# Optimization experiments

Measured on AMD Instinct MI355X. Metric: run time of the kernel, lower is better.

Reference implementation:

```python
"""Hybrid decoder trunk of DEPTH=2 residual layers over all positions.

layer 0 (even): one combined input projection partitioned into
  A: Mamba-2 SSD head group (causal depthwise conv on x/B/C, grouped B/C,
     chunked state-space-duality scan, SiLU(z) gate + grouped RMSNorm)
  B: chunked causal gMLP spatial-gating head group (u * (W_s v + b), W_s a
     lower-triangular 128x128 position-mixing matrix per channel group) with a
     SiLU gate path
  outputs concatenated -> one output projection.
layer 1 (odd): differential attention (two softmax maps, lambda-weighted
  difference, per-head RMSNorm) with a SiLU gate path -> output projection.
Pre-RMSNorm before each layer, plain residual adds, final RMSNorm.

Input  x: (BATCH, SEQ, D_MODEL) float32
Output  : (BATCH, SEQ, D_MODEL)
"""
import math
import jax, jax.numpy as jnp
from jax import lax
import numpy as np

D_MODEL = 2048
BATCH = 4
SEQ = 2048
DEPTH = 2

EXPAND = 2
MIX_WIDTH = EXPAND * D_MODEL
SSD_WIDTH = MIX_WIDTH // 2
SSD_HEAD_DIM = 64
SSD_HEADS = SSD_WIDTH // SSD_HEAD_DIM
SSD_GROUPS = 8
SSD_STATE = 128
SSD_CONV = 4
SSD_CHUNK = 128
SSD_CONV_DIM = SSD_WIDTH + 2 * SSD_GROUPS * SSD_STATE
SGU_WIDTH = MIX_WIDTH - SSD_WIDTH
SGU_CHUNK = 128
SGU_GROUPS = 16
SGU_GROUP_DIM = SGU_WIDTH // SGU_GROUPS
EVEN_SPLITS = (SSD_WIDTH, SSD_CONV_DIM, SSD_HEADS, SGU_WIDTH, SGU_WIDTH, SGU_WIDTH)
EVEN_IN = sum(EVEN_SPLITS)
DIFF_HEADS = 16
DIFF_HEAD_DIM = 128
DIFF_V_DIM = 2 * DIFF_HEAD_DIM
DIFF_WIDTH = DIFF_HEADS * DIFF_V_DIM
ODD_IN = 4 * DIFF_WIDTH
Q_BLOCK = 128
EPS = 1e-6
N_EVEN = (DEPTH + 1) // 2
N_ODD = DEPTH // 2


def rmsnorm(x, w):
    xf = x.astype(jnp.float32)
    y = xf * lax.rsqrt(jnp.mean(xf * xf, axis=-1, keepdims=True) + EPS)
    return (y * w.astype(jnp.float32)).astype(x.dtype)


def layernorm(x, w, b):
    xf = x.astype(jnp.float32)
    mu = jnp.mean(xf, axis=-1, keepdims=True)
    xc = xf - mu
    y = xc * lax.rsqrt(jnp.mean(xc * xc, axis=-1, keepdims=True) + EPS)
    return (y * w.astype(jnp.float32) + b.astype(jnp.float32)).astype(x.dtype)


def causal_depthwise_conv(x, w, b):
    K, C = w.shape
    y = lax.conv_general_dilated(x, w[:, None, :].astype(x.dtype), window_strides=(1,),
                                 padding=[(K - 1, 0)], dimension_numbers=('NWC', 'WIO', 'NWC'),
                                 feature_group_count=C)
    return y + b.astype(x.dtype)


def ssd_chunked(x, dt, a, bmat, cmat, d_skip):
    Bsz, S, H, P = x.shape
    G, N = bmat.shape[2], bmat.shape[3]
    R = H // G
    L = SSD_CHUNK
    nc = S // L
    xd = (x * dt[..., None].astype(x.dtype)).reshape(Bsz, nc, L, G, R, P)
    da = (dt.astype(jnp.float32) * a).reshape(Bsz, nc, L, G, R)
    da = jnp.moveaxis(da, 2, -1)
    cs = jnp.cumsum(da, axis=-1)
    bc = bmat.reshape(Bsz, nc, L, G, N)
    cc = cmat.reshape(Bsz, nc, L, G, N)
    causal = jnp.tril(jnp.ones((L, L), dtype=bool))
    seg = cs[..., :, None] - cs[..., None, :]
    decay = jnp.where(causal, jnp.exp(jnp.where(causal, seg, 0.0)), 0.0)
    cb = jnp.einsum('bclgn,bcsgn->bcgls', cc, bc)
    y_diag = jnp.einsum('bcgls,bcgrls,bcsgrp->bclgrp', cb, decay, xd)
    decay_to_end = jnp.exp(cs[..., -1:] - cs)
    states = jnp.einsum('bclgn,bcgrl,bclgrp->bcgrpn', bc, decay_to_end, xd).astype(jnp.float32)
    chunk_decay = jnp.exp(cs[..., -1])

    def step(h, inp):
        st, dec = inp
        return h * dec[..., None, None] + st, h

    h0 = jnp.zeros((Bsz, G, R, P, N), jnp.float32)
    _, prev = lax.scan(step, h0, (jnp.moveaxis(states, 1, 0), jnp.moveaxis(chunk_decay, 1, 0)))
    prev = jnp.moveaxis(prev, 0, 1)
    y_off = jnp.einsum('bclgn,bcgrpn,bcgrl->bclgrp', cc, prev, jnp.exp(cs))
    y = (y_diag + y_off).reshape(Bsz, S, H, P).astype(x.dtype)
    return y + x * d_skip[:, None].astype(x.dtype)


def even_mixer(h, w_in, conv_w, conv_b, dt_bias, a_log, d_skip, ssd_norm_w,
               sgu_ln_w, sgu_ln_b, sgu_ws, sgu_b, w_out):
    Bsz, S, _ = h.shape
    proj = h @ w_in
    z_a, xbc, dt_raw, z_b, u, v = jnp.split(proj, [int(c) for c in np.cumsum(EVEN_SPLITS)[:-1]], axis=-1)
    xbc = jax.nn.silu(causal_depthwise_conv(xbc, conv_w, conv_b))
    xs, bm, cm = jnp.split(xbc, [SSD_WIDTH, SSD_WIDTH + SSD_GROUPS * SSD_STATE], axis=-1)
    dt = jax.nn.softplus(dt_raw.astype(jnp.float32) + dt_bias.astype(jnp.float32))
    a = -jnp.exp(a_log.astype(jnp.float32))
    y = ssd_chunked(xs.reshape(Bsz, S, SSD_HEADS, SSD_HEAD_DIM), dt, a,
                    bm.reshape(Bsz, S, SSD_GROUPS, SSD_STATE),
                    cm.reshape(Bsz, S, SSD_GROUPS, SSD_STATE), d_skip)
    y = y.reshape(Bsz, S, SSD_WIDTH) * jax.nn.silu(z_a)
    y_a = rmsnorm(y.reshape(Bsz, S, SSD_GROUPS, SSD_WIDTH // SSD_GROUPS),
                  ssd_norm_w.reshape(SSD_GROUPS, -1)).reshape(Bsz, S, SSD_WIDTH)
    u = jax.nn.gelu(u)
    v = layernorm(jax.nn.gelu(v), sgu_ln_w, sgu_ln_b)
    nc = S // SGU_CHUNK
    vg = v.reshape(Bsz, nc, SGU_CHUNK, SGU_GROUPS, SGU_GROUP_DIM)
    ws = sgu_ws * jnp.tril(jnp.ones((SGU_CHUNK, SGU_CHUNK), sgu_ws.dtype))
    mixed = jnp.einsum('gts,bnsgc->bntgc', ws, vg) + sgu_b.T[:, :, None]
    y_b = u * mixed.reshape(Bsz, S, SGU_WIDTH) * jax.nn.silu(z_b)
    return jnp.concatenate([y_a, y_b], axis=-1) @ w_out


def odd_mixer(h, w_in, lam_q1, lam_k1, lam_q2, lam_k2, subln_w, w_out, lambda_init):
    Bsz, S, _ = h.shape
    proj = h @ w_in
    q, k, v, g = jnp.split(proj, 4, axis=-1)
    q = q.reshape(Bsz, S, DIFF_HEADS, 2, DIFF_HEAD_DIM).transpose(0, 2, 3, 1, 4)
    k = k.reshape(Bsz, S, DIFF_HEADS, 2, DIFF_HEAD_DIM).transpose(0, 2, 3, 1, 4)
    v = v.reshape(Bsz, S, DIFF_HEADS, DIFF_V_DIM).transpose(0, 2, 1, 3)
    lam = (jnp.exp(jnp.sum(lam_q1.astype(jnp.float32) * lam_k1.astype(jnp.float32)))
           - jnp.exp(jnp.sum(lam_q2.astype(jnp.float32) * lam_k2.astype(jnp.float32)))
           + lambda_init)
    scale = DIFF_HEAD_DIM ** -0.5
    outs = []
    for i in range(S // Q_BLOCK):
        end = (i + 1) * Q_BLOCK
        qb = q[:, :, :, i * Q_BLOCK:end]
        kb = k[:, :, :, :end]
        s = jnp.einsum('bhjqd,bhjkd->bhjqk', qb, kb).astype(jnp.float32) * scale
        qpos = i * Q_BLOCK + jnp.arange(Q_BLOCK)
        kpos = jnp.arange(end)
        s = jnp.where(kpos[None, :] <= qpos[:, None], s, -jnp.inf)
        p = jax.nn.softmax(s, axis=-1)
        attn = p[:, :, 0] - lam * p[:, :, 1]
        outs.append(jnp.einsum('bhqk,bhkd->bhqd', attn.astype(v.dtype), v[:, :, :end]))
    o = jnp.concatenate(outs, axis=2)
    o = rmsnorm(o, subln_w) * (1.0 - lambda_init)
    o = o.transpose(0, 2, 1, 3).reshape(Bsz, S, DIFF_WIDTH) * jax.nn.silu(g)
    return o @ w_out


def setup_inputs(seed: int = 0) -> dict:
    key = jax.random.key(seed)
    ks = jax.random.split(key, 24)
    f32 = jnp.float32
    nrm = lambda k, shape, s: jax.random.normal(k, shape, f32) * s
    dt0 = jnp.exp(jax.random.uniform(ks[5], (N_EVEN, SSD_HEADS), f32, math.log(1e-3), math.log(1e-1)))
    return {
        "x": nrm(ks[0], (BATCH, SEQ, D_MODEL), 1.0),
        "norm_w": 1.0 + nrm(ks[1], (DEPTH, D_MODEL), 0.02),
        "even_w_in": nrm(ks[2], (N_EVEN, D_MODEL, EVEN_IN), D_MODEL ** -0.5),
        "even_conv_w": nrm(ks[3], (N_EVEN, SSD_CONV, SSD_CONV_DIM), SSD_CONV ** -0.5),
        "even_conv_b": nrm(ks[4], (N_EVEN, SSD_CONV_DIM), 0.02),
        "even_dt_bias": dt0 + jnp.log(-jnp.expm1(-dt0)),
        "even_a_log": jnp.log(jax.random.uniform(ks[6], (N_EVEN, SSD_HEADS), f32, 1.0, 16.0)),
        "even_d_skip": 1.0 + nrm(ks[7], (N_EVEN, SSD_HEADS), 0.02),
        "even_ssd_norm_w": 1.0 + nrm(ks[8], (N_EVEN, SSD_WIDTH), 0.02),
        "even_sgu_ln_w": 1.0 + nrm(ks[9], (N_EVEN, SGU_WIDTH), 0.02),
        "even_sgu_ln_b": nrm(ks[10], (N_EVEN, SGU_WIDTH), 0.02),
        "even_sgu_ws": nrm(ks[11], (N_EVEN, SGU_GROUPS, SGU_CHUNK, SGU_CHUNK), SGU_CHUNK ** -0.5),
        "even_sgu_b": 1.0 + nrm(ks[12], (N_EVEN, SGU_GROUPS, SGU_CHUNK), 0.02),
        "even_w_out": nrm(ks[13], (N_EVEN, MIX_WIDTH, D_MODEL), MIX_WIDTH ** -0.5),
        "odd_w_in": nrm(ks[14], (N_ODD, D_MODEL, ODD_IN), D_MODEL ** -0.5),
        "odd_lam_q1": nrm(ks[15], (N_ODD, DIFF_HEAD_DIM), 0.1),
        "odd_lam_k1": nrm(ks[16], (N_ODD, DIFF_HEAD_DIM), 0.1),
        "odd_lam_q2": nrm(ks[17], (N_ODD, DIFF_HEAD_DIM), 0.1),
        "odd_lam_k2": nrm(ks[18], (N_ODD, DIFF_HEAD_DIM), 0.1),
        "odd_subln_w": 1.0 + nrm(ks[19], (N_ODD, DIFF_V_DIM), 0.02),
        "odd_w_out": nrm(ks[20], (N_ODD, DIFF_WIDTH, D_MODEL), DIFF_WIDTH ** -0.5),
        "final_norm_w": 1.0 + nrm(ks[21], (D_MODEL,), 0.02),
    }


def reference(x, norm_w, even_w_in, even_conv_w, even_conv_b, even_dt_bias, even_a_log,
              even_d_skip, even_ssd_norm_w, even_sgu_ln_w, even_sgu_ln_b, even_sgu_ws,
              even_sgu_b, even_w_out, odd_w_in, odd_lam_q1, odd_lam_k1, odd_lam_q2,
              odd_lam_k2, odd_subln_w, odd_w_out, final_norm_w):
    h = x
    for layer in range(DEPTH):
        hn = rmsnorm(h, norm_w[layer])
        i = layer // 2
        if layer % 2 == 0:
            h = h + even_mixer(hn, even_w_in[i], even_conv_w[i], even_conv_b[i], even_dt_bias[i],
                               even_a_log[i], even_d_skip[i], even_ssd_norm_w[i],
                               even_sgu_ln_w[i], even_sgu_ln_b[i], even_sgu_ws[i],
                               even_sgu_b[i], even_w_out[i])
        else:
            lambda_init = 0.8 - 0.6 * math.exp(-0.3 * layer)
            h = h + odd_mixer(hn, odd_w_in[i], odd_lam_q1[i], odd_lam_k1[i], odd_lam_q2[i],
                              odd_lam_k2[i], odd_subln_w[i], odd_w_out[i], lambda_init)
    return rmsnorm(h, final_norm_w)
```

## Files before the change

### kernel.hip

```cpp
#include <hip/hip_runtime.h>
#include <cstdio>
#include <cstdint>

namespace pg8 {
#define PG8_LAS __attribute__((address_space(3)))
typedef unsigned short bf16_t;
typedef short bf16x8 __attribute__((ext_vector_type(8)));
typedef float f32x4 __attribute__((ext_vector_type(4)));
typedef unsigned u32x4 __attribute__((ext_vector_type(4)));
constexpr int BM = 256, BK = 64, HALF = 128, HTB = HALF * BK * 2  , STAGE_BYTES = 8 * HTB, NXCD = 8, WGM = 8;

__host__ __device__ __forceinline__ int lds_byte(int r, int c) { const int st = (r >> 4) * 2 + (c >> 5), rr = r & 15, cc = c & 31, ob = rr * 64 + cc * 2; return st * 1024 + (ob ^ (((ob >> 9) & 1) << 5)); }
__host__ __device__ __forceinline__ void stage_rc(int b, int& R, int& C) { const int st = b / 1024, sb = b % 1024, swz = sb ^ (((sb >> 9) & 1) << 5); R = (st >> 1) * 16 + swz / 64; C = (st & 1) * 32 + (swz % 64) / 2; }
__host__ __device__ __forceinline__ int perm32(int rho) { const int n = rho >> 4, i = rho & 15; return 8 * (i >> 2) + 4 * n + (i & 3); }

struct Unit { int pm, pn; };
struct Gemm { const bf16_t* A; const bf16_t* Bt; int M, N, K; };

struct StaticOrder {
    int nM, nN, nwg, G, c;
    __host__ __device__ void init(int M, int N, int G_, int c_) { nM = M / BM; nN = N / BM; nwg = nM * nN; G = G_; c = c_; }
    __host__ __device__ bool next(int i, Unit& u) const {
        const long L = (long)i * G + c; if (L >= nwg) return false;
        int wgid = (int)L; { const int q = nwg / NXCD, r = nwg % NXCD, xcd = wgid % NXCD, off = wgid / NXCD; wgid = (xcd < r ? xcd * (q + 1) : r * (q + 1) + (xcd - r) * q) + off; }
        const int nig = WGM * nN, gid = wgid / nig, fm = gid * WGM, gsz = (nM - fm) < WGM ? (nM - fm) : WGM;
        u.pm = fm + ((wgid % nig) % gsz); u.pn = (wgid % nig) / gsz; return true;
    }
    __device__ __forceinline__ void a_ready(const Unit&) const {}
    __device__ __forceinline__ void done(const Unit&) const {}
};

__device__ __forceinline__ unsigned cvt_pk_bf16(float lo, float hi) { unsigned r; asm volatile("v_cvt_pk_bf16_f32 %0, %1, %2" : "=v"(r) : "v"(lo), "v"(hi)); return r; }

constexpr float RMS_EPS = 1e-6f;
template <int NP> struct EpiRowScaleBf16 {
    static constexpr bool PERM = true, AFTER_DRAIN = false;
    bf16_t* O; int ldc; const float* rs;
    __device__ __forceinline__ void operator()(const f32x4 (&acc)[2][2][4][2], const Unit& u, int wr, int wc, int fr, int fq) const {
        const int row0 = u.pm * BM + wr * 64 + fr, col0 = u.pn * BM + wc * 32 + 8 * fq;
#pragma unroll
        for (int ai = 0; ai < 2; ++ai)
#pragma unroll
            for (int m = 0; m < 4; ++m) {
                const int row = row0 + ai * HALF + m * 16;
                float sc;
                if (NP == 1) sc = rs[row];
                else { const f32x4 a = *(const f32x4*)(rs + (size_t)row * 8), b = *(const f32x4*)(rs + (size_t)row * 8 + 4);
                       sc = rsqrtf((((a[0] + a[1]) + (a[2] + a[3])) + ((b[0] + b[1]) + (b[2] + b[3]))) * (1.0f / 2048.0f) + RMS_EPS); }
                bf16_t* rowp = O + (size_t)row * ldc + col0;
#pragma unroll
                for (int bj = 0; bj < 2; ++bj) { const f32x4 v0 = acc[ai][bj][m][0] * sc, v1 = acc[ai][bj][m][1] * sc;
                    u32x4 w; w.x = cvt_pk_bf16(v0[0], v0[1]); w.y = cvt_pk_bf16(v0[2], v0[3]); w.z = cvt_pk_bf16(v1[0], v1[1]); w.w = cvt_pk_bf16(v1[2], v1[3]);
                    *(u32x4*)(rowp + bj * HALF) = w; }
            }
    }
};
template <bool WBF> struct EpiResid {
    static constexpr bool PERM = false, AFTER_DRAIN = true;
    const float* base; float* out; bf16_t* hb; float* ssqp; int ldc;
    __device__ __forceinline__ void fused(f32x4 (&acc)[2][2][4][2], const Unit& u, int wr, int wc, int fr, int fq, PG8_LAS unsigned char* lds, int wid, int lane) const {
        typedef unsigned u32x2v __attribute__((ext_vector_type(2)));
        PG8_LAS float* P = (PG8_LAS float*)lds;
        const int col0 = u.pn * BM + wc * 32 + 4 * fq;
#pragma unroll
        for (int ai = 0; ai < 2; ++ai)
#pragma unroll
            for (int m = 0; m < 4; ++m) {
                const int r = ai * HALF + wr * 64 + m * 16 + fr; const size_t off = (size_t)(u.pm * BM + r) * ldc + col0; float ss = 0.f;
#pragma unroll
                for (int bj = 0; bj < 2; ++bj)
#pragma unroll
                    for (int n = 0; n < 2; ++n) {
                        const f32x4 bs = *(const f32x4*)(base + off + bj * HALF + n * 16); const f32x4 h = bs + acc[ai][bj][m][n];
                        *(f32x4*)(out + off + bj * HALF + n * 16) = h;
                        if (WBF) { u32x2v w; w.x = cvt_pk_bf16(h[0], h[1]); w.y = cvt_pk_bf16(h[2], h[3]); *(u32x2v*)(hb + off + bj * HALF + n * 16) = w; }
                        ss += (h[0] * h[0] + h[1] * h[1]) + (h[2] * h[2] + h[3] * h[3]); }
                ss += __shfl_xor(ss, 16); ss += __shfl_xor(ss, 32);
                if (fq == 0) P[r * 4 + wc] = ss;
                if (m & 1) asm volatile("" ::: "memory");
            }
        asm volatile("s_waitcnt lgkmcnt(0)" ::: "memory"); __builtin_amdgcn_s_barrier(); asm volatile("" ::: "memory");
        const int tid = wid * 64 + lane;
        if (tid < 256) { const f32x4 p = *(const PG8_LAS f32x4*)(P + tid * 4); ssqp[(size_t)(u.pm * BM + tid) * 8 + u.pn] = (p[0] + p[1]) + (p[2] + p[3]); }
    }
};
template <class Epi, class Sched, bool ALIGN_EPI = false, bool SP2 = false>
__device__ __forceinline__ void gemm_phase(PG8_LAS unsigned char* lds, const Gemm g, const Sched& S, const Epi& E) {
    const int tid = threadIdx.x, wid = __builtin_amdgcn_readfirstlane(tid >> 6), lane = tid & 63, wr = wid >> 2, wc = wid & 3, fr = lane & 15, fq = lane >> 4;
    const int K = g.K, nt = K / BK;
    unsigned voffA[2], voffB[2];
#pragma unroll
    for (int i = 0; i < 2; ++i) { int R, C; stage_rc(tid * 16 + i * 8192, R, C); const int Rb = Epi::PERM ? ((R & ~31) + perm32(R & 31)) : R;
        voffA[i] = (unsigned)(R * K + C) * 2u; voffB[i] = (unsigned)(Rb * K + C) * 2u; }
    const size_t kstep = (size_t)(BK * 2);
    const size_t hstep = (size_t)HALF * K * 2;
    const size_t tstep = 2 * hstep;
    const unsigned ldsw = (unsigned)wid * 1024u;
    const int aoff = lds_byte(wr * 64 + fr, fq * 8), boff = lds_byte(wc * 32 + fr, fq * 8);
#define PG8_SA(b, h) (((b) * 2 + (h)) * HTB)
#define PG8_SB(b, h) ((4 + (b) * 2 + (h)) * HTB)
#define PG8_STAGE(bufoff, gbase, voff) do { _Pragma("unroll") for (int _i = 0; _i < 2; ++_i) \
        __builtin_amdgcn_global_load_lds((const unsigned*)((const char*)(gbase) + (voff)[_i]), (PG8_LAS unsigned*)(lds + (bufoff) + ldsw + _i * 8192), 16, 0, 0); } while (0)
#define PG8_LDA(dst, b, h) do { _Pragma("unroll") for (int m = 0; m < 4; ++m) _Pragma("unroll") for (int k = 0; k < 2; ++k) dst[m][k] = *(const PG8_LAS bf16x8*)(lds + PG8_SA(b, h) + aoff + m * 2048 + k * 1024); } while (0)
#define PG8_LDB(dst, b, h) do { _Pragma("unroll") for (int n = 0; n < 2; ++n) _Pragma("unroll") for (int k = 0; k < 2; ++k) dst[n][k] = *(const PG8_LAS bf16x8*)(lds + PG8_SB(b, h) + boff + n * 2048 + k * 1024); } while (0)
#define PG8_MMA(ai, bj, At, Bt) do { __builtin_amdgcn_s_setprio(1); _Pragma("unroll") for (int m = 0; m < 4; ++m) _Pragma("unroll") for (int n = 0; n < 2; ++n) _Pragma("unroll") for (int k = 0; k < 2; ++k) \
        acc[ai][bj][m][n] = __builtin_amdgcn_mfma_f32_16x16x32_bf16(Bt[n][k], At[m][k], acc[ai][bj][m][n], 0, 0, 0); __builtin_amdgcn_s_setprio(0); } while (0)
#define PG8_WAIT_V(n) asm volatile("s_waitcnt vmcnt(" #n ")" ::: "memory")
#define PG8_WAIT_L(n) asm volatile("s_waitcnt lgkmcnt(" #n ")" ::: "memory")
#define PG8_BAR __builtin_amdgcn_s_barrier()
#define PG8_SCHED __builtin_amdgcn_sched_barrier(0)
    Unit cur, nxt; int ui = 0;
    if (!S.next(0, cur)) return;
    f32x4 acc[2][2][4][2];
#pragma unroll
    for (int a = 0; a < 2; ++a)
#pragma unroll
        for (int b = 0; b < 2; ++b)
#pragma unroll
            for (int m = 0; m < 4; ++m)
#pragma unroll
                for (int n = 0; n < 2; ++n) acc[a][b][m][n] = (f32x4){0.f, 0.f, 0.f, 0.f};
    bf16x8 At[4][2], B0[2][2], B1[2][2];
    const char* cA = (const char*)g.A + (size_t)cur.pm * tstep; const char* cB = (const char*)g.Bt + (size_t)cur.pn * tstep;
    S.a_ready(cur);
    if constexpr (SP2) {
        PG8_STAGE(PG8_SB(0, 0), cB, voffB); PG8_STAGE(PG8_SB(0, 1), cB + hstep, voffB); PG8_STAGE(PG8_SA(0, 0), cA, voffA); PG8_STAGE(PG8_SA(0, 1), cA + hstep, voffA);
        if (wr == 1) PG8_BAR;
        PG8_WAIT_V(2); PG8_BAR;
        PG8_STAGE(PG8_SB(1, 0), cB + kstep, voffB); PG8_STAGE(PG8_SA(1, 0), cA + kstep, voffA); PG8_STAGE(PG8_SB(1, 1), cB + hstep + kstep, voffB);
        PG8_WAIT_V(6); PG8_BAR;
    } else {
        PG8_STAGE(PG8_SB(0, 0), cB, voffB); PG8_STAGE(PG8_SA(0, 0), cA, voffA); PG8_STAGE(PG8_SB(0, 1), cB + hstep, voffB); PG8_STAGE(PG8_SA(0, 1), cA + hstep, voffA);
        if (wr == 1) PG8_BAR;
        PG8_WAIT_V(4); PG8_BAR;
        PG8_STAGE(PG8_SB(1, 0), cB + kstep, voffB); PG8_STAGE(PG8_SA(1, 0), cA + kstep, voffA); PG8_STAGE(PG8_SB(1, 1), cB + hstep + kstep, voffB);
        PG8_WAIT_V(6); PG8_BAR;
    }
    for (;;) {
        const bool has_next = S.next(ui + 1, nxt);
        const char* nA = has_next ? (const char*)g.A + (size_t)nxt.pm * tstep : cA; const char* nB = has_next ? (const char*)g.Bt + (size_t)nxt.pn * tstep : cB;
        for (int t = 0; t < nt; t += 2) {
            const bool last = (t == nt - 2);
            const char* a1 = cA + (size_t)(t + 1) * kstep;
            const char* a2 = last ? nA : cA + (size_t)(t + 2) * kstep; const char* b2 = last ? nB : cB + (size_t)(t + 2) * kstep;
            const char* a3 = a2 + kstep; const char* b3 = b2 + kstep;
            if (last && has_next) S.a_ready(nxt);
            if constexpr (SP2) {
            PG8_LDB(B0, 0, 0); PG8_LDB(B1, 0, 1); PG8_SCHED; PG8_LDA(At, 0, 0); PG8_STAGE(PG8_SA(1, 1), a1 + hstep, voffA);
            PG8_WAIT_V(8); PG8_WAIT_L(0); PG8_BAR; PG8_MMA(0, 0, At, B0); PG8_MMA(0, 1, At, B1); PG8_BAR; PG8_SCHED;
            PG8_LDA(At, 0, 1); PG8_STAGE(PG8_SB(0, 0), b2, voffB); PG8_STAGE(PG8_SB(0, 1), b2 + hstep, voffB); PG8_STAGE(PG8_SA(0, 0), a2, voffA);
            PG8_WAIT_V(8); PG8_WAIT_L(0); PG8_BAR; PG8_MMA(1, 0, At, B0); PG8_MMA(1, 1, At, B1); PG8_BAR; PG8_SCHED;
            PG8_LDB(B0, 1, 0); PG8_LDB(B1, 1, 1); PG8_SCHED; PG8_LDA(At, 1, 0); PG8_STAGE(PG8_SA(0, 1), a2 + hstep, voffA);
            PG8_WAIT_V(8); PG8_WAIT_L(0); PG8_BAR; PG8_MMA(0, 0, At, B0); PG8_MMA(0, 1, At, B1); PG8_BAR; PG8_SCHED;
            PG8_LDA(At, 1, 1); PG8_STAGE(PG8_SB(1, 0), b3, voffB); PG8_STAGE(PG8_SB(1, 1), b3 + hstep, voffB); PG8_STAGE(PG8_SA(1, 0), a3, voffA);
            PG8_WAIT_V(8); PG8_WAIT_L(0); PG8_BAR; PG8_MMA(1, 0, At, B0); PG8_MMA(1, 1, At, B1); PG8_BAR; PG8_SCHED;
            } else {
            PG8_LDB(B0, 0, 0); PG8_SCHED; PG8_LDA(At, 0, 0); PG8_STAGE(PG8_SA(1, 1), a1 + hstep, voffA);
            PG8_WAIT_L(8); PG8_BAR; PG8_WAIT_L(0); PG8_MMA(0, 0, At, B0); PG8_BAR; PG8_SCHED;
            PG8_LDB(B1, 0, 1); PG8_STAGE(PG8_SB(0, 0), b2, voffB);
            PG8_BAR; PG8_WAIT_L(0); PG8_MMA(0, 1, At, B1); PG8_BAR;
            PG8_LDA(At, 0, 1); PG8_STAGE(PG8_SA(0, 0), a2, voffA);
            PG8_BAR; PG8_WAIT_L(0); PG8_MMA(1, 0, At, B0); PG8_BAR; PG8_SCHED;
            PG8_STAGE(PG8_SB(0, 1), b2 + hstep, voffB);
            PG8_WAIT_V(6); PG8_BAR; PG8_MMA(1, 1, At, B1); PG8_BAR;
            PG8_LDB(B0, 1, 0); PG8_SCHED; PG8_LDA(At, 1, 0); PG8_STAGE(PG8_SA(0, 1), a2 + hstep, voffA);
            PG8_WAIT_L(8); PG8_BAR; PG8_WAIT_L(0); PG8_MMA(0, 0, At, B0); PG8_BAR; PG8_SCHED;
            PG8_LDB(B1, 1, 1); PG8_STAGE(PG8_SB(1, 0), b3, voffB);
            PG8_BAR; PG8_WAIT_L(0); PG8_MMA(0, 1, At, B1); PG8_BAR;
            PG8_LDA(At, 1, 1); PG8_STAGE(PG8_SA(1, 0), a3, voffA);
            PG8_BAR; PG8_WAIT_L(0); PG8_MMA(1, 0, At, B0); PG8_BAR; PG8_SCHED;
            PG8_STAGE(PG8_SB(1, 1), b3 + hstep, voffB);
            PG8_WAIT_V(6); PG8_BAR; PG8_MMA(1, 1, At, B1); PG8_BAR;
            }
        }
        if constexpr (ALIGN_EPI) { if (wr == 0) PG8_BAR; }
        if constexpr (!Epi::AFTER_DRAIN) { E(acc, cur, wr, wc, fr, fq); S.done(cur); }
        if (!has_next) break;
#pragma unroll
        for (int a = 0; a < 2; ++a)
#pragma unroll
            for (int b = 0; b < 2; ++b)
#pragma unroll
                for (int m = 0; m < 4; ++m)
#pragma unroll
                    for (int n = 0; n < 2; ++n) acc[a][b][m][n] = (f32x4){0.f, 0.f, 0.f, 0.f};
        cur = nxt; cA = nA; cB = nB; ++ui;
        if constexpr (ALIGN_EPI) { if (wr == 1) PG8_BAR; }
    }
    PG8_WAIT_V(0);
    if constexpr (!ALIGN_EPI) { if (wr == 0) PG8_BAR; }
    PG8_BAR;
    if constexpr (Epi::AFTER_DRAIN) { E.fused(acc, cur, wr, wc, fr, fq, lds, wid, lane); S.done(cur); }
#undef PG8_SA
#undef PG8_SB
#undef PG8_STAGE
#undef PG8_LDA
#undef PG8_LDB
#undef PG8_MMA
#undef PG8_WAIT_V
#undef PG8_WAIT_L
#undef PG8_BAR
#undef PG8_SCHED
}

}

constexpr int NB = 4, S = 2048, M = NB * S, D = 2048;
constexpr int EVEN_IN = 12320, N1 = 12288;
constexpr int C_ZA = 0, C_XBC = 2048, C_ZB = 6144, C_U = 8192, C_V = 10240;
constexpr int XBC_W = 4096;
constexpr int ODD_IN = 16384, MIXW = 4096;
constexpr float EPS = 1e-6f;
constexpr float LAMBDA_INIT = 0.35550906759096924f;

constexpr size_t MiB = 1u << 20;
constexpr size_t WS_CTL = 0, CTL_ZERO_BYTES = 1 * MiB;
constexpr size_t WS_WIN0 = 1 * MiB;
constexpr size_t WS_WOUT0 = 49 * MiB;
constexpr size_t WS_WIN1 = 65 * MiB;
constexpr size_t WS_WOUT1 = 129 * MiB;
constexpr size_t WS_XB = 145 * MiB;
constexpr size_t WS_PROJ0 = 177 * MiB;
constexpr size_t WS_STATES = 369 * MiB;
constexpr size_t WS_YCAT = 433 * MiB;
constexpr size_t WS_DT = 497 * MiB;
constexpr size_t WS_RSTD0 = 498 * MiB;
constexpr size_t WS_SGU_MU = WS_RSTD0 + 128 * 1024;
constexpr size_t WS_SGU_RS = WS_SGU_MU + 64 * 1024;
constexpr size_t WS_SSQ1 = WS_RSTD0 + 256 * 1024;
constexpr size_t WS_SSQ2 = WS_RSTD0 + 512 * 1024;
constexpr size_t WS_CDEC = WS_RSTD0 + 768 * 1024;
constexpr size_t WS_END = 499 * MiB;
constexpr int CW_BAR = 4096;

#define GAS __attribute__((address_space(1)))
#define LAS __attribute__((address_space(3)))
typedef unsigned short bf16;
typedef unsigned v4u __attribute__((ext_vector_type(4)));
typedef unsigned v2u __attribute__((ext_vector_type(2)));
typedef float f32x4 __attribute__((ext_vector_type(4)));
typedef float f32x16 __attribute__((ext_vector_type(16)));
typedef short bf16x8 __attribute__((ext_vector_type(8)));
#define LDS_WAIT() asm volatile("s_waitcnt lgkmcnt(0)" ::: "memory")
#define VM_WAIT() asm volatile("s_waitcnt vmcnt(0)" ::: "memory")
__device__ __forceinline__ unsigned pk2(float lo, float hi) { return pg8::cvt_pk_bf16(lo, hi); }
__device__ __forceinline__ float bf2f(bf16 v) { return __uint_as_float(((unsigned)v) << 16); }
__device__ __forceinline__ bf16 f2bf(float f) { unsigned u = __float_as_uint(f); return (bf16)((u + 0x7fffu + ((u >> 16) & 1u)) >> 16); }
__device__ __forceinline__ float sigmoidf_(float v) { return 1.f / (1.f + __expf(-v)); }
__device__ __forceinline__ float siluf_(float v) { return v * sigmoidf_(v); }
__device__ __forceinline__ float geluf_(float v) { const float c = 0.7978845608028654f; float t = tanhf(c * (v + 0.044715f * v * v * v)); return 0.5f * v * (1.f + t); }
__device__ __forceinline__ float softplusf_(float v) { return v > 20.f ? v : log1pf(__expf(v)); }
__device__ __forceinline__ float wave_sum(float v) {
#pragma unroll
    for (int o = 1; o < 64; o <<= 1) v += __shfl_xor(v, o);
    return v;
}

#define XB_TMO      128
#define XB_XCNT(j)  (256  + 64 * (j))
#define XB_XSUB(j)  (1280 + 64 * (j))
#define XB_XGEN(j)  (2304 + 64 * (j))
#define XB_TOP      3328
#define XB_TOPGEN   3392
#define XCD_BAR_WORDS 3456
#define XB_SPIN_CAP (1u << 25)

__device__ __forceinline__ unsigned xb_ld(unsigned* p)              { return __hip_atomic_load(p, __ATOMIC_RELAXED, __HIP_MEMORY_SCOPE_AGENT); }
__device__ __forceinline__ unsigned xb_add(unsigned* p, unsigned v) { return __hip_atomic_fetch_add(p, v, __ATOMIC_RELAXED, __HIP_MEMORY_SCOPE_AGENT); }
__device__ __forceinline__ unsigned xb_xcc_id() { return (unsigned)__builtin_amdgcn_s_getreg((3 << 11) | 20) & 0xFu; }
#define XB_SPIN(cond, bar) do { unsigned _sp = 0; while (cond) { __builtin_amdgcn_s_sleep(1); \
    if ((++_sp & 255u) == 0u) { if (xb_ld(&(bar)[XB_TMO])) break; if (_sp > XB_SPIN_CAP) { atomicAdd(&(bar)[XB_TMO], 1u); break; } } } } while (0)

struct XcdBarrier {
    unsigned* bar; unsigned x;
    volatile LAS unsigned* st;
};

__device__ __forceinline__ XcdBarrier xcd_barrier_post(unsigned* bar, volatile LAS unsigned* st) {
    XcdBarrier b; b.bar = bar; b.x = xb_xcc_id(); b.st = st;
    if (threadIdx.x == 0) (void)xb_add(&bar[XB_XCNT(b.x)], 1u);
    return b;
}
__device__ __forceinline__ void xcd_barrier_complete(unsigned* bar, unsigned x, unsigned& nloc, unsigned& nx) {
    const unsigned G = gridDim.x * gridDim.y * gridDim.z;
    unsigned sum, cnt, mine, sp = 0u;
    for (;;) {
        sum = 0u; cnt = 0u; mine = 0u;
#pragma unroll
        for (unsigned j = 0; j < 16; ++j) { const unsigned c = xb_ld(&bar[XB_XCNT(j)]); sum += c; cnt += (c > 0u) ? 1u : 0u; mine = (j == x) ? c : mine; }
        if (sum == G) break;
        __builtin_amdgcn_s_sleep(1);
        if ((++sp & 255u) == 0u) { if (xb_ld(&bar[XB_TMO])) break; if (sp > XB_SPIN_CAP) { atomicAdd(&bar[XB_TMO], 1u); break; } }
    }
    nloc = mine > 0u ? mine : 1u; nx = cnt > 0u ? cnt : 1u;
}

__device__ __forceinline__ void xcd_barrier(const XcdBarrier& b) {
    asm volatile("s_waitcnt vmcnt(0)" ::: "memory");
    __syncthreads();
    if (threadIdx.x == 0) {
        unsigned* bar = b.bar;
        __builtin_amdgcn_s_waitcnt(0);
        unsigned nloc = b.st[0], nx = b.st[1];
        if (nloc == 0u) { xcd_barrier_complete(bar, b.x, nloc, nx); b.st[0] = nloc; b.st[1] = nx; }
        const unsigned old = xb_add(&bar[XB_XSUB(b.x)], 1u);
        const unsigned gen = old / nloc;
        if (old + 1u == (gen + 1u) * nloc) {
            __builtin_amdgcn_fence(__ATOMIC_RELEASE, "agent");
            asm volatile("s_waitcnt vmcnt(0)" ::: "memory");
            const unsigned og = xb_add(&bar[XB_TOP], 1u);
            const unsigned tg = og / nx;
            if (og + 1u == (tg + 1u) * nx) xb_add(&bar[XB_TOPGEN], 1u);
            else XB_SPIN(xb_ld(&bar[XB_TOPGEN]) == tg, bar);
            __builtin_amdgcn_fence(__ATOMIC_ACQUIRE, "agent");
            xb_add(&bar[XB_XGEN(b.x)], 1u);
            asm volatile("s_waitcnt vmcnt(0)" ::: "memory");
        } else {
            XB_SPIN(xb_ld(&bar[XB_XGEN(b.x)]) == gen, bar);
            __builtin_amdgcn_fence(__ATOMIC_ACQUIRE, "agent");
            asm volatile("s_waitcnt vmcnt(0)" ::: "memory");
        }
    }
    __syncthreads();
}


constexpr int NWAVES = 8;
constexpr int LDS_BYTES = 163840;
constexpr int LDSCTL_OFF = LDS_BYTES - 256;
struct Frame {
    LAS unsigned char* lds;
    volatile LAS unsigned* MISC;
    unsigned* ctl;
    int tid, lane, wave, G;
    const float* in[22]; float* out;
    bf16 *Wt_in0, *Wt_out0, *Wt_in1, *Wt_out1, *xb, *proj0, *ycat, *h1b, *qkvg, *ocat;
    float *dt, *rstd0, *ssq1, *ssq2;
};
enum InIdx { I_X = 0, I_NORMW, I_WIN0, I_CONVW, I_CONVB, I_DTB, I_ALOG, I_DSKIP, I_SSDNW, I_LNW, I_LNB, I_SGUWS, I_SGUB, I_WOUT0, I_WIN1, I_LQ1, I_LK1, I_LQ2, I_LK2, I_SUBW, I_WOUT1, I_FW };

__device__ __forceinline__ void p0_transpose_item(const float* W, int ldw, int K, bf16* WT, int nblk, int shift_from, int shift, const float* ksc, LAS float* scr, int item, int lane) {
    const int kb = item / nblk, nb = item % nblk, k0 = 64 * kb, n0 = 32 * nb, ns = n0 + (n0 >= shift_from ? shift : 0);
#pragma unroll 8
    for (int i = 0; i < 32; ++i) { const int kk = 2 * i + (lane >> 5); float v = W[(size_t)(k0 + kk) * ldw + ns + (lane & 31)]; if (ksc) v *= ksc[k0 + kk]; scr[kk * 33 + (lane & 31)] = v; }
    LDS_WAIT(); asm volatile("" ::: "memory");
    const int c = lane & 7;
#pragma unroll
    for (int j = 0; j < 4; ++j) { const int n = (lane >> 3) + 8 * j; const LAS float* s = scr + (8 * c) * 33 + n;
        v4u o; o.x = pk2(s[0 * 33], s[1 * 33]); o.y = pk2(s[2 * 33], s[3 * 33]); o.z = pk2(s[4 * 33], s[5 * 33]); o.w = pk2(s[6 * 33], s[7 * 33]);
        *(GAS v4u*)(WT + (size_t)(n0 + n) * K + k0 + 8 * c) = o; }
    LDS_WAIT(); asm volatile("" ::: "memory");
}
__device__ __forceinline__ void p0_prologue(Frame& F) {
    {
        LAS float* scr = (LAS float*)(F.lds + F.wave * 16384);
        const int gw = (int)blockIdx.x * NWAVES + F.wave, NGW = F.G * NWAVES;
        constexpr int I_A = (D / 64) * (N1 / 32), I_B = (MIXW / 64) * (D / 32), I_C = (D / 64) * (ODD_IN / 32), I_D = I_B;
        constexpr int NITEMS = I_A + I_B + I_C + I_D;
        const float* nw = F.in[I_NORMW];
        for (int it = gw; it < NITEMS; it += NGW) {
            int r = it;
            if (r < I_A) { p0_transpose_item(F.in[I_WIN0], EVEN_IN, D, F.Wt_in0, N1 / 32, 6144, 32, nw, scr, r, F.lane); continue; } r -= I_A;
            if (r < I_B) { p0_transpose_item(F.in[I_WOUT0], D, MIXW, F.Wt_out0, D / 32, 1 << 30, 0, nullptr, scr, r, F.lane); continue; } r -= I_B;
            if (r < I_C) { p0_transpose_item(F.in[I_WIN1], ODD_IN, D, F.Wt_in1, ODD_IN / 32, 1 << 30, 0, nw + D, scr, r, F.lane); continue; } r -= I_C;
            p0_transpose_item(F.in[I_WOUT1], D, MIXW, F.Wt_out1, D / 32, 1 << 30, 0, nullptr, scr, r, F.lane);
        }
    }
    __syncthreads();
    constexpr int TROW = 4112;
    LAS unsigned char* tile = F.lds;
    LAS float* rst = (LAS float*)(F.lds + 32 * TROW);
    const float* x = F.in[I_X]; const float* nw0 = F.in[I_NORMW]; const float* wdt = F.in[I_WIN0] + 6144; const float* dtb = F.in[I_DTB];
    for (int blk = blockIdx.x; blk < M / 32; blk += F.G) {
        for (int i = 0; i < 4; ++i) {
            const int rl = F.wave * 4 + i, row = blk * 32 + rl;
            const GAS f32x4* xr = (const GAS f32x4*)(x + (size_t)row * D) + F.lane;
            f32x4 v[8]; float ss = 0.f;
#pragma unroll
            for (int j = 0; j < 8; ++j) { v[j] = xr[64 * j]; ss += (v[j][0] * v[j][0] + v[j][1] * v[j][1]) + (v[j][2] * v[j][2] + v[j][3] * v[j][3]); }
            ss = wave_sum(ss);
            const float rstd = rsqrtf(ss * (1.0f / D) + EPS);
            if (F.lane == 0) { F.rstd0[row] = rstd; rst[rl] = rstd; }
            GAS v2u* o8 = (GAS v2u*)(F.xb + (size_t)row * D) + F.lane;
#pragma unroll
            for (int j = 0; j < 8; ++j) { v2u w; w.x = pk2(v[j][0], v[j][1]); w.y = pk2(v[j][2], v[j][3]); o8[64 * j] = w; *(LAS v2u*)(tile + rl * TROW + (64 * j + F.lane) * 8) = w; }
        }
        LDS_WAIT(); __syncthreads();
        const int r32 = F.lane & 31, hi = F.lane >> 5;
        f32x16 acc = {};
        for (int ks = 0; ks < 16; ++ks) {
            const int k0 = 256 * F.wave + 16 * ks + 8 * hi;
            const bf16x8 a = *(const LAS bf16x8*)(tile + r32 * TROW + k0 * 2);
            float wv[8];
#pragma unroll
            for (int j = 0; j < 8; ++j) wv[j] = wdt[(size_t)(k0 + j) * EVEN_IN + r32] * nw0[k0 + j];
            v4u bw; bw.x = pk2(wv[0], wv[1]); bw.y = pk2(wv[2], wv[3]); bw.z = pk2(wv[4], wv[5]); bw.w = pk2(wv[6], wv[7]);
            acc = __builtin_amdgcn_mfma_f32_32x32x16_bf16(a, __builtin_bit_cast(bf16x8, bw), acc, 0, 0, 0);
        }
        LDS_WAIT(); __syncthreads();
        LAS float* red = (LAS float*)F.lds;
#pragma unroll
        for (int r = 0; r < 16; ++r) { const int row = (r & 3) + 8 * (r >> 2) + 4 * hi; red[(F.wave * 32 + row) * 33 + r32] = acc[r]; }
        LDS_WAIT(); __syncthreads();
        for (int idx = F.tid; idx < 1024; idx += NWAVES * 64) {
            const int row = idx >> 5, h = idx & 31; float s = 0.f;
#pragma unroll
            for (int w = 0; w < 8; ++w) s += red[(w * 32 + row) * 33 + h];
            F.dt[(size_t)(blk * 32 + row) * 32 + h] = softplusf_(s * rst[row] + dtb[h]);
        }
        LDS_WAIT(); __syncthreads();
    }
}
__device__ __forceinline__ void final_norm(Frame& F) {
    const int gw = (int)blockIdx.x * NWAVES + F.wave, NGW = F.G * NWAVES;
    const GAS f32x4* fw = (const GAS f32x4*)F.in[I_FW] + F.lane;
    for (int row = gw; row < M; row += NGW) {
        GAS f32x4* o = (GAS f32x4*)(F.out + (size_t)row * D) + F.lane;
        const f32x4 a = *(const f32x4*)(F.ssq2 + (size_t)row * 8), b = *(const f32x4*)(F.ssq2 + (size_t)row * 8 + 4);
        const float rs = rsqrtf((((a[0] + a[1]) + (a[2] + a[3])) + ((b[0] + b[1]) + (b[2] + b[3]))) * (1.0f / D) + EPS);
        f32x4 v[8];
#pragma unroll
        for (int j = 0; j < 8; ++j) v[j] = o[64 * j];
#pragma unroll
        for (int j = 0; j < 8; ++j) o[64 * j] = v[j] * rs * fw[64 * j];
    }
}


__device__ __forceinline__ float half_sum256(float v, LAS float* red, int t) {
    v = wave_sum(v);
    __syncthreads();
    if ((t & 63) == 0) red[t >> 6] = v;
    __syncthreads();
    return red[0] + red[1] + red[2] + red[3];
}
__device__ __forceinline__ void ph_ssd_naive(Frame& F, float* y) {
    constexpr int TB = 32;
    const int half = F.tid >> 8, tid = F.tid & 255;
    LAS float* xs_s = (LAS float*)(F.lds + half * 49152); LAS float* B_s = xs_s + TB * 64; LAS float* C_s = B_s + TB * 128; LAS float* dt_s = C_s + TB * 128;
    const bf16* proj0 = F.proj0; const float* conv_w = F.in[I_CONVW]; const float* conv_b = F.in[I_CONVB];
    for (int vb0 = (int)blockIdx.x * 2; vb0 < 128; vb0 += F.G * 2) {
        const int vb = vb0 + half, b = vb >> 5, hd = vb & 31, g = hd >> 2;
        const int p = tid >> 2, nq = tid & 3;
        const float a = -__expf(F.in[I_ALOG][hd]), Dk = F.in[I_DSKIP][hd];
        float h[32];
#pragma unroll
        for (int i = 0; i < 32; ++i) h[i] = 0.f;
        for (int t0 = 0; t0 < S; t0 += TB) {
            for (int idx = tid; idx < TB * 320; idx += 256) {
                const int tt = idx / 320, cc = idx % 320;
                const int ch = cc < 64 ? hd * 64 + cc : (cc < 192 ? 2048 + g * 128 + (cc - 64) : 3072 + g * 128 + (cc - 192));
                const int t = t0 + tt;
                float acc = conv_b[ch];
#pragma unroll
                for (int k = 0; k < 4; ++k) { const int ts = t - 3 + k; if (ts >= 0) acc += conv_w[k * XBC_W + ch] * bf2f(proj0[(size_t)(b * S + ts) * N1 + C_XBC + ch]); }
                const float v = siluf_(acc);
                if (cc < 64) xs_s[tt * 64 + cc] = v; else if (cc < 192) B_s[tt * 128 + cc - 64] = v; else C_s[tt * 128 + cc - 192] = v;
            }
            if (tid < TB) dt_s[tid] = F.dt[(size_t)(b * S + t0 + tid) * 32 + hd];
            __syncthreads();
            for (int tt = 0; tt < TB; ++tt) {
                const float dtv = dt_s[tt], dA = __expf(dtv * a), xv = xs_s[tt * 64 + p], xd = dtv * xv;
                float acc = 0.f;
#pragma unroll
                for (int i = 0; i < 32; ++i) { const int n = i * 4 + nq; h[i] = h[i] * dA + xd * B_s[tt * 128 + n]; acc += C_s[tt * 128 + n] * h[i]; }
                acc += __shfl_xor(acc, 1); acc += __shfl_xor(acc, 2);
                if (nq == 0) y[(size_t)(b * S + t0 + tt) * 2048 + hd * 64 + p] = acc + Dk * xv;
            }
            __syncthreads();
        }
    }
}
__device__ __forceinline__ void ph_sgu_stats_naive(Frame& F, float* mu, float* rs) {
    const int half = F.tid >> 8, t = F.tid & 255;
    LAS float* red = (LAS float*)(F.lds + 131072) + half * 4;
    for (int r0 = (int)blockIdx.x * 2; r0 < M; r0 += F.G * 2) {
        const int r = r0 + half;
        float v[8]; float s = 0.f;
#pragma unroll
        for (int i = 0; i < 8; ++i) { v[i] = geluf_(bf2f(F.proj0[(size_t)r * N1 + C_V + t + 256 * i])); s += v[i]; }
        const float mean = half_sum256(s, red, t) / 2048.f;
        float q = 0.f;
#pragma unroll
        for (int i = 0; i < 8; ++i) { const float d = v[i] - mean; q += d * d; }
        const float var = half_sum256(q, red, t) / 2048.f;
        if (t == 0) { mu[r] = mean; rs[r] = rsqrtf(var + EPS); }
    }
}
__device__ __forceinline__ void ph_ssd_gate_naive(Frame& F, const float* y) {
    const int half = F.tid >> 8, t = F.tid & 255; const float* nw = F.in[I_SSDNW];
    for (int r0 = (int)blockIdx.x * 2; r0 < M; r0 += F.G * 2) {
        const int r = r0 + half;
        float v[8]; float ss = 0.f;
#pragma unroll
        for (int i = 0; i < 8; ++i) { const int ch = t * 8 + i; const float z = bf2f(F.proj0[(size_t)r * N1 + C_ZA + ch]); v[i] = y[(size_t)r * 2048 + ch] * siluf_(z); ss += v[i] * v[i]; }
#pragma unroll
        for (int o = 1; o < 32; o <<= 1) ss += __shfl_xor(ss, o);
        const float rsv = rsqrtf(ss / 256.f + EPS);
#pragma unroll
        for (int i = 0; i < 8; ++i) { const int ch = t * 8 + i; F.ycat[(size_t)r * MIXW + ch] = f2bf(v[i] * rsv * nw[ch]); }
    }
}
__device__ __forceinline__ void ph_sgu_naive(Frame& F, const float* mu, const float* rs) {
    const int half = F.tid >> 8, tid = F.tid & 255;
    LAS float* vln = (LAS float*)(F.lds + half * 32768);
    const float* ln_w = F.in[I_LNW]; const float* ln_b = F.in[I_LNB]; const float* wsg = F.in[I_SGUWS]; const float* sb = F.in[I_SGUB];
    for (int vb0 = (int)blockIdx.x * 2; vb0 < 32 * 64; vb0 += F.G * 2) {
        const int vb = vb0 + half, bx = vb & 31, bn = vb >> 5, g = bx >> 1, hf = bx & 1, row0 = bn * 128;
        for (int idx = tid; idx < 128 * 64; idx += 256) {
            const int s = idx >> 6, c = idx & 63, ch = g * 128 + hf * 64 + c, r = row0 + s;
            const float gv = geluf_(bf2f(F.proj0[(size_t)r * N1 + C_V + ch]));
            vln[s * 64 + c] = (gv - mu[r]) * rs[r] * ln_w[ch] + ln_b[ch];
        }
        __syncthreads();
        const int c = tid & 63, tq = tid >> 6, ch = g * 128 + hf * 64 + c;
        for (int t = tq; t < 128; t += 4) {
            const float* wr = wsg + ((size_t)g * 128 + t) * 128;
            float acc = 0.f;
            for (int s = 0; s <= t; ++s) acc += wr[s] * vln[s * 64 + c];
            acc += sb[g * 128 + t];
            const int r = row0 + t;
            const float u = geluf_(bf2f(F.proj0[(size_t)r * N1 + C_U + ch])), zb = bf2f(F.proj0[(size_t)r * N1 + C_ZB + ch]);
            F.ycat[(size_t)r * MIXW + 2048 + ch] = f2bf(u * acc * siluf_(zb));
        }
        __syncthreads();
    }
}
__device__ __forceinline__ void ph_attn_naive(Frame& F) {
    const int w = F.wave, lane = F.lane;
    LAS float* sc0 = (LAS float*)(F.lds + w * 16384); LAS float* sc1 = sc0 + S;
    const bf16* qkvg = F.qkvg; const float* lq1 = F.in[I_LQ1]; const float* lk1 = F.in[I_LK1]; const float* lq2 = F.in[I_LQ2]; const float* lk2 = F.in[I_LK2]; const float* subw = F.in[I_SUBW];
    float l1 = lq1[lane] * lk1[lane] + lq1[lane + 64] * lk1[lane + 64], l2 = lq2[lane] * lk2[lane] + lq2[lane + 64] * lk2[lane + 64];
    l1 = wave_sum(l1); l2 = wave_sum(l2);
    const float lam = __expf(l1) - __expf(l2) + LAMBDA_INIT;
    const float scale = 0.08838834764831845f;
    for (int vb = (int)blockIdx.x; vb < (S / 8) * 16 * NB; vb += F.G) {
        const int qg = vb % (S / 8), hd = (vb / (S / 8)) & 15, b = vb / ((S / 8) * 16);
        const int q = qg * 8 + w;
        const size_t row = (size_t)b * S + q;
        const unsigned qa = *(const unsigned*)(qkvg + row * ODD_IN + hd * 256 + 2 * lane);
        const unsigned qb = *(const unsigned*)(qkvg + row * ODD_IN + hd * 256 + 128 + 2 * lane);
        const float q1x = __uint_as_float(qa << 16), q1y = __uint_as_float(qa & 0xffff0000u), q2x = __uint_as_float(qb << 16), q2y = __uint_as_float(qb & 0xffff0000u);
        float m0 = -INFINITY, m1 = -INFINITY;
        for (int key = 0; key <= q; ++key) {
            const size_t kr = ((size_t)b * S + key) * ODD_IN + 4096 + hd * 256;
            const unsigned ka = *(const unsigned*)(qkvg + kr + 2 * lane), kb = *(const unsigned*)(qkvg + kr + 128 + 2 * lane);
            float s0 = q1x * __uint_as_float(ka << 16) + q1y * __uint_as_float(ka & 0xffff0000u);
            float s1 = q2x * __uint_as_float(kb << 16) + q2y * __uint_as_float(kb & 0xffff0000u);
            s0 = wave_sum(s0) * scale; s1 = wave_sum(s1) * scale;
            if (lane == 0) { sc0[key] = s0; sc1[key] = s1; }
            m0 = fmaxf(m0, s0); m1 = fmaxf(m1, s1);
        }
        LDS_WAIT();
        float e0 = 0.f, e1 = 0.f;
        for (int key = lane; key <= q; key += 64) { const float p0 = __expf(sc0[key] - m0), p1 = __expf(sc1[key] - m1); sc0[key] = p0; sc1[key] = p1; e0 += p0; e1 += p1; }
        e0 = wave_sum(e0); e1 = wave_sum(e1);
        LDS_WAIT();
        const float i0 = 1.f / e0, i1 = lam / e1;
        float o[4] = {0.f, 0.f, 0.f, 0.f};
        for (int key = 0; key <= q; ++key) {
            const float a = sc0[key] * i0 - sc1[key] * i1;
            const uint2 vv = *(const uint2*)(qkvg + ((size_t)b * S + key) * ODD_IN + 8192 + hd * 256 + 4 * lane);
            o[0] += a * __uint_as_float(vv.x << 16); o[1] += a * __uint_as_float(vv.x & 0xffff0000u);
            o[2] += a * __uint_as_float(vv.y << 16); o[3] += a * __uint_as_float(vv.y & 0xffff0000u);
        }
        float ss = o[0] * o[0] + o[1] * o[1] + o[2] * o[2] + o[3] * o[3];
        ss = wave_sum(ss);
        const float rsv = rsqrtf(ss / 256.f + EPS) * (1.f - LAMBDA_INIT);
#pragma unroll
        for (int i = 0; i < 4; ++i) {
            const int dv = 4 * lane + i;
            const float gt = bf2f(qkvg[row * ODD_IN + 12288 + hd * 256 + dv]);
            F.ocat[row * MIXW + hd * 256 + dv] = f2bf(o[i] * rsv * subw[dv] * siluf_(gt));
        }
        LDS_WAIT();
    }
}


namespace att {
constexpr int STAGE = 65536, KOFF = 16384, VOFF = 32768;
constexpr float CEXP = 0.08838834764831845f * 1.4426950408889634f;
typedef short v4i16_t __attribute__((ext_vector_type(4)));
__device__ __forceinline__ v4i16_t vtr(LAS unsigned char* p) { return __builtin_amdgcn_ds_read_tr16_b64_v4i16((LAS v4i16_t*)p); }
__device__ __forceinline__ float swap_max(float v) { auto rr = __builtin_amdgcn_permlane32_swap(__float_as_uint(v), __float_as_uint(v), false, false); return fmaxf(__uint_as_float(rr[0]), __uint_as_float(rr[1])); }
__device__ __forceinline__ float swap_sum(float v) { auto rr = __builtin_amdgcn_permlane32_swap(__float_as_uint(v), __float_as_uint(v), false, false); return __uint_as_float(rr[0]) + __uint_as_float(rr[1]); }
__device__ __forceinline__ int crow(int r, int hi) { return (r & 3) + 8 * (r >> 2) + 4 * hi; }
}
__device__ __forceinline__ void attn_phase(Frame& F) {
    using namespace att;
    const int w = F.wave, map = w >> 2, sb = w & 3;
    LAS unsigned char* lds = F.lds;
    const bf16* qkvg = F.qkvg;
    const int vcu = ((int)blockIdx.x & 7) * (F.G >> 3) + ((int)blockIdx.x >> 3);
    for (int vu = vcu; vu < 64 * 4; vu += F.G) {
        const int bh = vu >> 2, s4 = vu & 3, b = bh >> 4, h = bh & 15;
        for (int ui = 0; ui < 4; ++ui) {
            const int qb = ui == 0 ? 15 - s4 : (ui == 1 ? 11 - s4 : (ui == 2 ? 4 + s4 : s4));
            const int q0 = qb * 128, NT = (q0 + 128) / 64, rb = q0 / 32 + sb;
            int lane = F.lane; asm volatile("" : "+v"(lane));
            const int r32 = lane & 31, hi = lane >> 5;
            unsigned koff[2];
#pragma unroll
            for (int i = 0; i < 2; ++i) { const int key = 8 * w + 4 * i + (lane >> 4), p = lane & 15, c = p ^ (key & 15); koff[i] = (unsigned)(key * ODD_IN + c * 8); }
            const unsigned voff0 = (unsigned)((lane >> 2) * ODD_IN + 32 * w + 8 * (lane & 3));
            const int kq = 4 * hi + ((lane & 15) >> 2);
            const int kbase = map * KOFF + r32 * 256, kswz = r32 & 15;
            const int vbase = VOFF + kq * 64 + 32 * ((lane >> 4) & 1) + 8 * (lane & 3);
            const bf16* kg = qkvg + (size_t)b * S * ODD_IN + 4096 + h * 256;
            const bf16* vg = qkvg + (size_t)b * S * ODD_IN + 8192 + h * 256;
            bf16x8 qf[8];
            { const bf16* qp = qkvg + ((size_t)b * S + q0 + 32 * sb + r32) * ODD_IN + h * 256 + map * 128 + 8 * hi;
#pragma unroll
              for (int ks = 0; ks < 8; ++ks) qf[ks] = *(const bf16x8*)(qp + 16 * ks); }
            f32x16 O[8];
#pragma unroll
            for (int i = 0; i < 8; ++i) O[i] = (f32x16){};
            float m = -1e30f, l = 0.f;
#define ATT_ISSUE(t, st) do { const size_t _ro = (size_t)(t) * 64 * ODD_IN; \
                _Pragma("unroll") for (int _i = 0; _i < 2; ++_i) { \
                    __builtin_amdgcn_global_load_lds((const unsigned*)(kg + _ro + koff[_i]), (LAS unsigned*)(lds + (st) * STAGE + (2 * w + _i) * 1024), 16, 0, 0); \
                    __builtin_amdgcn_global_load_lds((const unsigned*)(kg + _ro + 128 + koff[_i]), (LAS unsigned*)(lds + (st) * STAGE + KOFF + (2 * w + _i) * 1024), 16, 0, 0); } \
                _Pragma("unroll") for (int _i = 0; _i < 4; ++_i) \
                    __builtin_amdgcn_global_load_lds((const unsigned*)(vg + _ro + voff0 + (size_t)_i * 16 * ODD_IN), (LAS unsigned*)(lds + (st) * STAGE + VOFF + (4 * w + _i) * 1024), 16, 0, 0); } while (0)
            ATT_ISSUE(0, 0);
            for (int t = 0; t < NT; ++t) {
                asm volatile("s_waitcnt vmcnt(0)" ::: "memory"); __syncthreads();
                if (t + 1 < NT) ATT_ISSUE(t + 1, (t + 1) & 1);
                LAS unsigned char* st = lds + (t & 1) * STAGE;
#pragma unroll
                for (int kh = 0; kh < 2; ++kh) {
                    const int hidx = 2 * t + kh;
                    if (hidx <= rb) {
                        f32x16 p = (f32x16){};
#pragma unroll
                        for (int ks = 0; ks < 8; ++ks) {
                            const bf16x8 kf = *(const LAS bf16x8*)(st + kbase + kh * 8192 + (((2 * ks + hi) ^ kswz) << 4));
                            p = __builtin_amdgcn_mfma_f32_32x32x16_bf16(kf, qf[ks], p, 0, 0, 0);
                        }
                        if (hidx == rb) {
#pragma unroll
                            for (int r = 0; r < 16; ++r) if (crow(r, hi) > r32) p[r] = -INFINITY;
                        }
                        float tm = p[0];
#pragma unroll
                        for (int r = 1; r < 16; ++r) tm = fmaxf(tm, p[r]);
                        tm = swap_max(tm);
                        const float mn = fmaxf(m, tm);
                        if (__any(mn > m)) {
                            const float al = __builtin_amdgcn_exp2f((m - mn) * CEXP);
                            l *= al;
#pragma unroll
                            for (int i = 0; i < 8; ++i) O[i] = O[i] * al;
                        }
                        m = mn;
                        const float mc = -mn * CEXP;
                        float ls = 0.f;
#pragma unroll
                        for (int r = 0; r < 16; ++r) { p[r] = __builtin_amdgcn_exp2f(__builtin_fmaf(p[r], CEXP, mc)); ls += p[r]; }
                        l += ls;
                        v4u pw0, pw1;
                        pw0.x = pk2(p[0], p[1]); pw0.y = pk2(p[2], p[3]); pw0.z = pk2(p[4], p[5]); pw0.w = pk2(p[6], p[7]);
                        pw1.x = pk2(p[8], p[9]); pw1.y = pk2(p[10], p[11]); pw1.z = pk2(p[12], p[13]); pw1.w = pk2(p[14], p[15]);
                        const bf16x8 pf0 = __builtin_bit_cast(bf16x8, pw0), pf1 = __builtin_bit_cast(bf16x8, pw1);
#pragma unroll
                        for (int s2 = 0; s2 < 2; ++s2) {
#pragma unroll
                            for (int blk = 0; blk < 8; ++blk) {
                                LAS unsigned char* vp = st + vbase + blk * 4096 + (32 * kh + 16 * s2) * 64;
                                const v4i16_t lo = vtr(vp), hi4 = vtr(vp + 8 * 64);
                                const bf16x8 vf = (bf16x8){lo[0], lo[1], lo[2], lo[3], hi4[0], hi4[1], hi4[2], hi4[3]};
                                O[blk] = __builtin_amdgcn_mfma_f32_32x32x16_bf16(vf, s2 == 0 ? pf0 : pf1, O[blk], 0, 0, 0);
                            }
                        }
                    }
                }
            }
#undef ATT_ISSUE
            const float ltot = swap_sum(l);
            float lam = 1.0f;
            if (map == 1) { const float* lq1 = F.in[I_LQ1]; const float* lk1 = F.in[I_LK1]; const float* lq2 = F.in[I_LQ2]; const float* lk2 = F.in[I_LK2];
                float l1 = lq1[lane] * lk1[lane] + lq1[lane + 64] * lk1[lane + 64], l2 = lq2[lane] * lk2[lane] + lq2[lane + 64] * lk2[lane + 64];
                l1 = wave_sum(l1); l2 = wave_sum(l2); lam = __expf(l1) - __expf(l2) + LAMBDA_INIT; }
            const float inv = lam / ltot;
            LDS_WAIT(); __syncthreads();
            LAS float* X = (LAS float*)(lds + sb * 32768);
            if (map == 1) {
#pragma unroll
                for (int blk = 0; blk < 8; ++blk)
#pragma unroll
                    for (int r = 0; r < 16; ++r) X[(32 * blk + crow(r, hi)) * 32 + r32] = O[blk][r] * inv;
            }
            LDS_WAIT(); __syncthreads();
            if (map == 0) {
                float ss = 0.f;
#pragma unroll
                for (int blk = 0; blk < 8; ++blk)
#pragma unroll
                    for (int r = 0; r < 16; ++r) { const float o = O[blk][r] * inv - X[(32 * blk + crow(r, hi)) * 32 + r32]; O[blk][r] = o; ss += o * o; }
                ss = swap_sum(ss);
                const float rsv = rsqrtf(ss * (1.0f / 256.0f) + EPS) * (1.0f - LAMBDA_INIT);
                LDS_WAIT();
                LAS unsigned char* T = lds + sb * 32768;
#pragma unroll
                for (int blk = 0; blk < 8; ++blk)
#pragma unroll
                    for (int g4 = 0; g4 < 4; ++g4) {
                        v2u pk; pk.x = pk2(O[blk][4 * g4] * rsv, O[blk][4 * g4 + 1] * rsv); pk.y = pk2(O[blk][4 * g4 + 2] * rsv, O[blk][4 * g4 + 3] * rsv);
                        *(LAS v2u*)(T + r32 * 528 + (32 * blk + 8 * g4 + 4 * hi) * 2) = pk;
                    }
                LDS_WAIT();
                const int ch = lane & 31;
                const float* subw = F.in[I_SUBW];
                const f32x4 sw0 = *(const f32x4*)(subw + ch * 8), sw1 = *(const f32x4*)(subw + ch * 8 + 4);
#pragma unroll 4
                for (int it = 0; it < 16; ++it) {
                    const int row = it * 2 + (lane >> 5);
                    const size_t grow = (size_t)b * S + q0 + 32 * sb + row;
                    const v4u ov = *(const LAS v4u*)(T + row * 528 + ch * 16);
                    const v4u gv = *(const v4u*)(qkvg + grow * ODD_IN + 12288 + h * 256 + ch * 8);
                    float o8[8], g8[8];
                    o8[0] = __uint_as_float(ov.x << 16); o8[1] = __uint_as_float(ov.x & 0xffff0000u); o8[2] = __uint_as_float(ov.y << 16); o8[3] = __uint_as_float(ov.y & 0xffff0000u);
                    o8[4] = __uint_as_float(ov.z << 16); o8[5] = __uint_as_float(ov.z & 0xffff0000u); o8[6] = __uint_as_float(ov.w << 16); o8[7] = __uint_as_float(ov.w & 0xffff0000u);
                    g8[0] = __uint_as_float(gv.x << 16); g8[1] = __uint_as_float(gv.x & 0xffff0000u); g8[2] = __uint_as_float(gv.y << 16); g8[3] = __uint_as_float(gv.y & 0xffff0000u);
                    g8[4] = __uint_as_float(gv.z << 16); g8[5] = __uint_as_float(gv.z & 0xffff0000u); g8[6] = __uint_as_float(gv.w << 16); g8[7] = __uint_as_float(gv.w & 0xffff0000u);
                    v4u res;
                    res.x = pk2(o8[0] * sw0[0] * siluf_(g8[0]), o8[1] * sw0[1] * siluf_(g8[1]));
                    res.y = pk2(o8[2] * sw0[2] * siluf_(g8[2]), o8[3] * sw0[3] * siluf_(g8[3]));
                    res.z = pk2(o8[4] * sw1[0] * siluf_(g8[4]), o8[5] * sw1[1] * siluf_(g8[5]));
                    res.w = pk2(o8[6] * sw1[2] * siluf_(g8[6]), o8[7] * sw1[3] * siluf_(g8[7]));
                    *(v4u*)(F.ocat + grow * MIXW + h * 256 + ch * 8) = res;
                }
            }
            LDS_WAIT(); __syncthreads();
        }
    }
}


__device__ __forceinline__ float gelu_fast(float v) { const float z = 0.7978845608028654f * (v + 0.044715f * v * v * v); return v * __builtin_amdgcn_rcpf(1.0f + __expf(-2.0f * z)); }
__device__ __forceinline__ float silu_fast(float v) { return v * __builtin_amdgcn_rcpf(1.0f + __expf(-v)); }
__device__ __forceinline__ void unpack8(const v4u r, float (&f)[8]) {
    f[0] = __uint_as_float(r.x << 16); f[1] = __uint_as_float(r.x & 0xffff0000u); f[2] = __uint_as_float(r.y << 16); f[3] = __uint_as_float(r.y & 0xffff0000u);
    f[4] = __uint_as_float(r.z << 16); f[5] = __uint_as_float(r.z & 0xffff0000u); f[6] = __uint_as_float(r.w << 16); f[7] = __uint_as_float(r.w & 0xffff0000u);
}
__device__ __forceinline__ void sgu_stats_phase(Frame& F, float* mu, float* rs) {
    const int gw = (int)blockIdx.x * NWAVES + F.wave, NGW = F.G * NWAVES, lane = F.lane;
    for (int row = gw; row < M; row += NGW) {
        const v4u* vp = (const v4u*)(F.proj0 + (size_t)row * N1 + C_V) + lane;
        float g[32]; float sm = 0.f;
#pragma unroll
        for (int i = 0; i < 4; ++i) { float f[8]; unpack8(vp[64 * i], f);
#pragma unroll
            for (int j = 0; j < 8; ++j) { g[8 * i + j] = gelu_fast(f[j]); sm += g[8 * i + j]; } }
        const float mean = wave_sum(sm) * (1.0f / 2048.0f);
        float q = 0.f;
#pragma unroll
        for (int i = 0; i < 32; ++i) { const float d = g[i] - mean; q += d * d; }
        const float var = wave_sum(q) * (1.0f / 2048.0f);
        if (lane == 0) { mu[row] = mean; rs[row] = rsqrtf(var + EPS); }
    }
}
__device__ __forceinline__ void sgu_phase(Frame& F, const float* mu, const float* rs) {
    const int tid = F.tid, lane = F.lane, w = F.wave, r32 = lane & 31, hi = lane >> 5;
    LAS unsigned char* lds = F.lds;
    LAS unsigned char* VIMG = lds;
    LAS float* MT = (LAS float*)(lds + 32768);
    const bf16* proj0 = F.proj0; const float* ln_w = F.in[I_LNW]; const float* ln_b = F.in[I_LNB]; const float* wsg = F.in[I_SGUWS]; const float* sb = F.in[I_SGUB];
    const int ck = tid & 15;
    for (int item = (int)blockIdx.x; item < 64 * 16; item += F.G) {
        const int g = item & 15, row0 = (item >> 4) * 128;
        const int chb = g * 128 + ck * 8;
        v4u ur[4], zr[4];
        { float lw[8], lb[8];
#pragma unroll
          for (int j = 0; j < 8; ++j) { lw[j] = ln_w[chb + j]; lb[j] = ln_b[chb + j]; }
#pragma unroll
          for (int i = 0; i < 4; ++i) {
              const int s = (tid >> 4) + 32 * i; const size_t ro = (size_t)(row0 + s) * N1;
              const v4u vr = *(const v4u*)(proj0 + ro + C_V + chb);
              ur[i] = *(const v4u*)(proj0 + ro + C_U + chb); zr[i] = *(const v4u*)(proj0 + ro + C_ZB + chb);
              const float m_ = mu[row0 + s], r_ = rs[row0 + s];
              float f[8]; unpack8(vr, f);
#pragma unroll
              for (int j = 0; j < 8; ++j) f[j] = (gelu_fast(f[j]) - m_) * r_ * lw[j] + lb[j];
              v4u o; o.x = pk2(f[0], f[1]); o.y = pk2(f[2], f[3]); o.z = pk2(f[4], f[5]); o.w = pk2(f[6], f[7]);
              *(LAS v4u*)(VIMG + (ck >> 2) * 8192 + s * 64 + (ck & 3) * 16) = o;
          } }
        LDS_WAIT(); __syncthreads();
        { const int tb = w >> 1, cb0 = 2 * (w & 1), t = 32 * tb + r32;
          f32x16 acc0 = {}, acc1 = {};
          const float* wrow = wsg + ((size_t)g * 128 + t) * 128 + 8 * hi;
          LAS unsigned char* vb = VIMG + cb0 * 8192 + (8 * hi + ((lane & 15) >> 2)) * 64 + 32 * ((lane >> 4) & 1) + 8 * (lane & 3);
          for (int ks = 0; ks < 2 * tb + 2; ++ks) {
              const f32x4 w0 = *(const f32x4*)(wrow + 16 * ks), w1 = *(const f32x4*)(wrow + 16 * ks + 4);
              const int s0 = 16 * ks + 8 * hi;
              float wv[8] = {w0[0], w0[1], w0[2], w0[3], w1[0], w1[1], w1[2], w1[3]};
#pragma unroll
              for (int j = 0; j < 8; ++j) wv[j] = (s0 + j <= t) ? wv[j] : 0.f;
              v4u aw; aw.x = pk2(wv[0], wv[1]); aw.y = pk2(wv[2], wv[3]); aw.z = pk2(wv[4], wv[5]); aw.w = pk2(wv[6], wv[7]);
              const bf16x8 af = __builtin_bit_cast(bf16x8, aw);
              LAS unsigned char* vp = vb + ks * 16 * 64;
              const att::v4i16_t b0l = att::vtr(vp), b0h = att::vtr(vp + 4 * 64), b1l = att::vtr(vp + 8192), b1h = att::vtr(vp + 8192 + 4 * 64);
              const bf16x8 bf0 = (bf16x8){b0l[0], b0l[1], b0l[2], b0l[3], b0h[0], b0h[1], b0h[2], b0h[3]};
              const bf16x8 bf1 = (bf16x8){b1l[0], b1l[1], b1l[2], b1l[3], b1h[0], b1h[1], b1h[2], b1h[3]};
              acc0 = __builtin_amdgcn_mfma_f32_32x32x16_bf16(af, bf0, acc0, 0, 0, 0);
              acc1 = __builtin_amdgcn_mfma_f32_32x32x16_bf16(af, bf1, acc1, 0, 0, 0);
          }
          const float* bp = sb + g * 128 + 32 * tb + 4 * hi;
#pragma unroll
          for (int q4 = 0; q4 < 4; ++q4) { const f32x4 bv = *(const f32x4*)(bp + 8 * q4);
#pragma unroll
              for (int i = 0; i < 4; ++i) { const int r = 4 * q4 + i, tt = 32 * tb + att::crow(r, hi);
                  MT[tt * 132 + 32 * cb0 + r32] = acc0[r] + bv[i]; MT[tt * 132 + 32 * cb0 + 32 + r32] = acc1[r] + bv[i]; } }
        }
        LDS_WAIT(); __syncthreads();
#pragma unroll
        for (int i = 0; i < 4; ++i) {
            const int t = (tid >> 4) + 32 * i;
            const f32x4 m0 = *(const LAS f32x4*)(MT + t * 132 + ck * 8), m1 = *(const LAS f32x4*)(MT + t * 132 + ck * 8 + 4);
            float u[8], z[8]; unpack8(ur[i], u); unpack8(zr[i], z);
            const float mm[8] = {m0[0], m0[1], m0[2], m0[3], m1[0], m1[1], m1[2], m1[3]};
            float y[8];
#pragma unroll
            for (int j = 0; j < 8; ++j) y[j] = gelu_fast(u[j]) * mm[j] * silu_fast(z[j]);
            v4u o; o.x = pk2(y[0], y[1]); o.y = pk2(y[2], y[3]); o.z = pk2(y[4], y[5]); o.w = pk2(y[6], y[7]);
            *(v4u*)(F.ycat + (size_t)(row0 + t) * MIXW + 2048 + chb) = o;
        }
    }
    LDS_WAIT(); __syncthreads();
}


namespace ssd {
constexpr int XIMG = 0, BIMG = 65536, CIMG = 98304, CSOFF = 135168, DTOFF = CSOFF + 2048, YT = 65536, YT_PITCH = 528;
__device__ __forceinline__ void dt_scan(Frame& F, int row0, int g) {
    if (F.wave < 4) {
        const int hl = F.wave, hg = 4 * g + hl, lane = F.lane, t0 = 2 * lane;
        LAS float* CS = (LAS float*)(F.lds + CSOFF) + hl * 128; LAS float* DTS = (LAS float*)(F.lds + DTOFF) + hl * 128;
        const float a = -__expf(F.in[I_ALOG][hg]);
        const float d0 = F.dt[(size_t)(row0 + t0) * 32 + hg], d1 = F.dt[(size_t)(row0 + t0 + 1) * 32 + hg];
        const float x0 = d0 * a, x1 = d1 * a; float sc = x0 + x1;
#pragma unroll
        for (int o = 1; o < 64; o <<= 1) { const float v = __shfl_up(sc, o); if (lane >= o) sc += v; }
        CS[t0] = sc - x1; CS[t0 + 1] = sc; DTS[t0] = d0; DTS[t0 + 1] = d1;
    }
}
template <bool WITH_C, class Sink>
__device__ __forceinline__ void conv_tile(Frame& F, int row0, int g, bool has_halo, const Sink& sink) {
    const int chunk = F.lane, seg = F.wave;
    if (!WITH_C && chunk >= 48) return;
    const int ch = chunk < 32 ? g * 256 + chunk * 8 : (chunk < 48 ? 2048 + g * 128 + (chunk - 32) * 8 : 3072 + g * 128 + (chunk - 48) * 8);
    const float* cw = F.in[I_CONVW] + ch; const float* cb = F.in[I_CONVB] + ch;
    float w0[8], w1[8], w2[8], w3[8], bs[8];
#pragma unroll
    for (int j = 0; j < 8; ++j) { w0[j] = cw[j]; w1[j] = cw[XBC_W + j]; w2[j] = cw[2 * XBC_W + j]; w3[j] = cw[3 * XBC_W + j]; bs[j] = cb[j]; }
    const bf16* src = F.proj0 + (size_t)row0 * N1 + C_XBC + ch;
    const int t0 = 16 * seg;
    float r0[8], r1[8], r2[8];
    if (t0 > 0 || has_halo) { unpack8(*(const v4u*)(src + (ptrdiff_t)(t0 - 3) * N1), r0); unpack8(*(const v4u*)(src + (ptrdiff_t)(t0 - 2) * N1), r1); unpack8(*(const v4u*)(src + (ptrdiff_t)(t0 - 1) * N1), r2); }
    else {
#pragma unroll
        for (int j = 0; j < 8; ++j) { r0[j] = 0.f; r1[j] = 0.f; r2[j] = 0.f; } }
#pragma unroll
    for (int hb = 0; hb < 2; ++hb) {
        v4u raw[8];
#pragma unroll
        for (int i = 0; i < 8; ++i) raw[i] = *(const v4u*)(src + (size_t)(t0 + 8 * hb + i) * N1);
#pragma unroll
        for (int i = 0; i < 8; ++i) {
            float cur[8], o[8]; unpack8(raw[i], cur);
#pragma unroll
            for (int j = 0; j < 8; ++j) { const float a = bs[j] + w0[j] * r0[j] + w1[j] * r1[j] + w2[j] * r2[j] + w3[j] * cur[j]; o[j] = silu_fast(a); r0[j] = r1[j]; r1[j] = r2[j]; r2[j] = cur[j]; }
            sink(t0 + 8 * hb + i, 8 * hb + i, chunk, o);
        }
        asm volatile("" ::: "memory");
    }
}
}
__device__ __forceinline__ void ssd_phase_a(Frame& F, float* states, float* cdec) {
    using namespace ssd;
    const int lane = F.lane, w = F.wave, r32 = lane & 31, hi = lane >> 5;
    LAS unsigned char* lds = F.lds;
    for (int item = (int)blockIdx.x; item < NB * 16 * 8; item += F.G) {
        const int g = item & 7, c = (item >> 3) & 15, b = item >> 7, row0 = b * S + c * 128;
        dt_scan(F, row0, g);
        LDS_WAIT(); __syncthreads();
        { LAS float* CS = (LAS float*)(lds + CSOFF); LAS float* DTS = (LAS float*)(lds + DTOFF);
          if (F.tid < 4) cdec[(b * 16 + c) * 32 + 4 * g + F.tid] = __expf(CS[F.tid * 128 + 127]);
          const bool isx = lane < 32; const int hl = isx ? (lane >> 3) : 0;
          const int abase = isx ? (XIMG + (lane >> 2) * 8192 + (lane & 3) * 16) : (BIMG + ((lane - 32) >> 2) * 8192 + ((lane - 32) & 3) * 16);
          const float csend = CS[hl * 128 + 127];
          conv_tile<false>(F, row0, g, c > 0, [&](int t, int t15, int chunk, float (&o)[8]) {
              const float wt = isx ? DTS[hl * 128 + t] * __expf(csend - CS[hl * 128 + t]) : 1.0f;
              v4u pk; pk.x = pk2(o[0] * wt, o[1] * wt); pk.y = pk2(o[2] * wt, o[3] * wt); pk.z = pk2(o[4] * wt, o[5] * wt); pk.w = pk2(o[6] * wt, o[7] * wt);
              *(LAS v4u*)(lds + abase + t * 64) = pk; }); }
        LDS_WAIT(); __syncthreads();
        { f32x16 acc[4];
#pragma unroll
          for (int i = 0; i < 4; ++i) acc[i] = (f32x16){};
          LAS unsigned char* ab = lds + XIMG + w * 8192 + (8 * hi + ((lane & 15) >> 2)) * 64 + 32 * ((lane >> 4) & 1) + 8 * (lane & 3);
          LAS unsigned char* bb = lds + BIMG + (8 * hi + ((lane & 15) >> 2)) * 64 + 32 * ((lane >> 4) & 1) + 8 * (lane & 3);
#pragma unroll 2
          for (int ks = 0; ks < 8; ++ks) {
              const att::v4i16_t al = att::vtr(ab + ks * 1024), ah = att::vtr(ab + ks * 1024 + 256);
              const bf16x8 af = (bf16x8){al[0], al[1], al[2], al[3], ah[0], ah[1], ah[2], ah[3]};
#pragma unroll
              for (int nb = 0; nb < 4; ++nb) {
                  const att::v4i16_t bl = att::vtr(bb + nb * 8192 + ks * 1024), bh = att::vtr(bb + nb * 8192 + ks * 1024 + 256);
                  const bf16x8 bfr = (bf16x8){bl[0], bl[1], bl[2], bl[3], bh[0], bh[1], bh[2], bh[3]};
                  acc[nb] = __builtin_amdgcn_mfma_f32_32x32x16_bf16(af, bfr, acc[nb], 0, 0, 0);
              }
          }
          float* sp = states + ((size_t)((b * 16 + c) * 32 + 4 * g + (w >> 1)) * 64 + 32 * (w & 1)) * 128;
#pragma unroll
          for (int nb = 0; nb < 4; ++nb)
#pragma unroll
              for (int r = 0; r < 16; ++r) sp[att::crow(r, hi) * 128 + 32 * nb + r32] = acc[nb][r];
        }
        LDS_WAIT(); __syncthreads();
    }
}
__device__ __forceinline__ void ssd_phase_b(Frame& F, const float* states, const float* cdec, bf16* prev) {
    for (int gid = (int)blockIdx.x * (NWAVES * 64) + F.tid; gid < NB * 32 * 64 * 16; gid += F.G * NWAVES * 64) {
        const int nck = gid & 15, p = (gid >> 4) & 63, hg = (gid >> 10) & 31, b = gid >> 15;
        f32x4 h0 = {0.f, 0.f, 0.f, 0.f}, h1 = {0.f, 0.f, 0.f, 0.f};
#pragma unroll 5
        for (int c = 0; c < 15; ++c) {
            const size_t off = ((size_t)((b * 16 + c) * 32 + hg) * 64 + p) * 128 + nck * 8;
            const f32x4 s0 = *(const f32x4*)(states + off), s1 = *(const f32x4*)(states + off + 4);
            const float cd = cdec[(b * 16 + c) * 32 + hg];
            h0 = h0 * cd + s0; h1 = h1 * cd + s1;
            v4u pk; pk.x = pk2(h0[0], h0[1]); pk.y = pk2(h0[2], h0[3]); pk.z = pk2(h1[0], h1[1]); pk.w = pk2(h1[2], h1[3]);
            *(v4u*)(prev + off + (size_t)32 * 64 * 128) = pk;
        }
    }
}
__device__ __forceinline__ void ssd_phase_c(Frame& F, const bf16* prev) {
    using namespace ssd;
    const int lane = F.lane, w = F.wave, tid = F.tid, r32 = lane & 31, hi = lane >> 5;
    LAS unsigned char* lds = F.lds;
    const float* dsk = F.in[I_DSKIP]; const float* nw = F.in[I_SSDNW];
    for (int item = (int)blockIdx.x; item < NB * 16 * 8; item += F.G) {
        const int g = item & 7, c = (item >> 3) & 15, b = item >> 7, row0 = b * S + c * 128;
        dt_scan(F, row0, g);
        { const bool isx = lane < 32; const int cc = (lane - 32) & 15;
          const int xbase = XIMG + (lane >> 2) * 8192 + (lane & 3) * 16, bcbase = lane < 48 ? BIMG : CIMG;
          conv_tile<true>(F, row0, g, c > 0, [&](int t, int t15, int chunk, float (&o)[8]) {
              v4u pk; pk.x = pk2(o[0], o[1]); pk.y = pk2(o[2], o[3]); pk.z = pk2(o[4], o[5]); pk.w = pk2(o[6], o[7]);
              const int addr = isx ? (xbase + t * 64) : (bcbase + t * 256 + ((cc ^ t15) << 4));
              *(LAS v4u*)(lds + addr) = pk; }); }
        LDS_WAIT(); __syncthreads();
        {
            const int lb = w & 3, hp = w >> 2, l = 32 * lb + r32;
            LAS float* CS = (LAS float*)(lds + CSOFF); LAS float* DTS = (LAS float*)(lds + DTOFF);
            f32x16 acc[2][2];
#pragma unroll
            for (int j = 0; j < 2; ++j)
#pragma unroll
                for (int pb = 0; pb < 2; ++pb) acc[j][pb] = (f32x16){};
            bf16x8 cf[8];
#pragma unroll
            for (int ks = 0; ks < 8; ++ks) cf[ks] = *(const LAS bf16x8*)(lds + CIMG + l * 256 + (((2 * ks + hi) ^ (l & 15)) << 4));
            float csl[2];
#pragma unroll
            for (int j = 0; j < 2; ++j) csl[j] = CS[(2 * hp + j) * 128 + l];
            if (c > 0) {
#pragma unroll
                for (int j = 0; j < 2; ++j) {
                    const bf16* pp = prev + ((size_t)((b * 16 + c) * 32 + 4 * g + 2 * hp + j) * 64 + r32) * 128 + 8 * hi;
#pragma unroll
                    for (int pb = 0; pb < 2; ++pb) {
#pragma unroll
                        for (int ks = 0; ks < 8; ++ks) {
                            const bf16x8 pf = *(const bf16x8*)(pp + (size_t)pb * 32 * 128 + 16 * ks);
                            acc[j][pb] = __builtin_amdgcn_mfma_f32_32x32x16_bf16(pf, cf[ks], acc[j][pb], 0, 0, 0);
                        }
                    }
                    const float e = __expf(csl[j]);
                    acc[j][0] = acc[j][0] * e; acc[j][1] = acc[j][1] * e;
                }
            }
            LAS unsigned char* xb0 = lds + XIMG + (4 * hi + ((lane & 15) >> 2)) * 64 + 32 * ((lane >> 4) & 1) + 8 * (lane & 3);
            for (int sbk = 0; sbk <= lb; ++sbk) {
                f32x16 X = (f32x16){};
                const int srow = 32 * sbk + r32;
#pragma unroll
                for (int ks = 0; ks < 8; ++ks) {
                    const bf16x8 bfr = *(const LAS bf16x8*)(lds + BIMG + srow * 256 + (((2 * ks + hi) ^ (srow & 15)) << 4));
                    X = __builtin_amdgcn_mfma_f32_32x32x16_bf16(bfr, cf[ks], X, 0, 0, 0);
                }
#pragma unroll
                for (int j = 0; j < 2; ++j) {
                    const int hl = 2 * hp + j;
                    float xh[16];
#pragma unroll
                    for (int q4 = 0; q4 < 4; ++q4) {
                        const f32x4 cs4 = *(const LAS f32x4*)(CS + hl * 128 + 32 * sbk + 8 * q4 + 4 * hi), dt4 = *(const LAS f32x4*)(DTS + hl * 128 + 32 * sbk + 8 * q4 + 4 * hi);
#pragma unroll
                        for (int i = 0; i < 4; ++i) { const int r = 4 * q4 + i, s_ = 32 * sbk + 8 * q4 + 4 * hi + i;
                            const float v = X[r] * __expf(csl[j] - cs4[i]) * dt4[i]; xh[r] = (s_ <= l) ? v : 0.f; }
                    }
                    v4u p0, p1;
                    p0.x = pk2(xh[0], xh[1]); p0.y = pk2(xh[2], xh[3]); p0.z = pk2(xh[4], xh[5]); p0.w = pk2(xh[6], xh[7]);
                    p1.x = pk2(xh[8], xh[9]); p1.y = pk2(xh[10], xh[11]); p1.z = pk2(xh[12], xh[13]); p1.w = pk2(xh[14], xh[15]);
                    const bf16x8 pf0 = __builtin_bit_cast(bf16x8, p0), pf1 = __builtin_bit_cast(bf16x8, p1);
#pragma unroll
                    for (int s2 = 0; s2 < 2; ++s2)
#pragma unroll
                        for (int pb = 0; pb < 2; ++pb) {
                            LAS unsigned char* xp = xb0 + (2 * hl + pb) * 8192 + (32 * sbk + 16 * s2) * 64;
                            const att::v4i16_t lo = att::vtr(xp), hi4 = att::vtr(xp + 8 * 64);
                            const bf16x8 xf = (bf16x8){lo[0], lo[1], lo[2], lo[3], hi4[0], hi4[1], hi4[2], hi4[3]};
                            acc[j][pb] = __builtin_amdgcn_mfma_f32_32x32x16_bf16(xf, s2 == 0 ? pf0 : pf1, acc[j][pb], 0, 0, 0);
                        }
                }
            }
            LDS_WAIT(); __syncthreads();
#pragma unroll
            for (int j = 0; j < 2; ++j)
#pragma unroll
                for (int pb = 0; pb < 2; ++pb)
#pragma unroll
                    for (int q4 = 0; q4 < 4; ++q4) {
                        v2u pk; pk.x = pk2(acc[j][pb][4 * q4], acc[j][pb][4 * q4 + 1]); pk.y = pk2(acc[j][pb][4 * q4 + 2], acc[j][pb][4 * q4 + 3]);
                        *(LAS v2u*)(lds + YT + l * YT_PITCH + ((2 * hp + j) * 64 + 32 * pb + 8 * q4 + 4 * hi) * 2) = pk;
                    }
        }
        LDS_WAIT(); __syncthreads();
        {
            const int ckk = tid & 31, chg = g * 256 + ckk * 8;
            const float Dk = dsk[4 * g + (ckk >> 3)];
            float nwv[8];
#pragma unroll
            for (int j = 0; j < 8; ++j) nwv[j] = nw[chg + j];
#pragma unroll 2
            for (int i = 0; i < 8; ++i) {
                const int t = (tid >> 5) + 16 * i;
                const v4u yr = *(const LAS v4u*)(lds + YT + t * YT_PITCH + ckk * 16);
                const v4u xr = *(const LAS v4u*)(lds + XIMG + (ckk >> 2) * 8192 + t * 64 + (ckk & 3) * 16);
                const v4u zr = *(const v4u*)(F.proj0 + (size_t)(row0 + t) * N1 + C_ZA + chg);
                float y[8], x[8], z[8]; unpack8(yr, y); unpack8(xr, x); unpack8(zr, z);
                float v[8]; float ss = 0.f;
#pragma unroll
                for (int j = 0; j < 8; ++j) { v[j] = (y[j] + Dk * x[j]) * silu_fast(z[j]); ss += v[j] * v[j]; }
#pragma unroll
                for (int o = 1; o < 32; o <<= 1) ss += __shfl_xor(ss, o);
                const float rsv = rsqrtf(ss * (1.0f / 256.0f) + EPS);
                v4u o; o.x = pk2(v[0] * rsv * nwv[0], v[1] * rsv * nwv[1]); o.y = pk2(v[2] * rsv * nwv[2], v[3] * rsv * nwv[3]);
                o.z = pk2(v[4] * rsv * nwv[4], v[5] * rsv * nwv[5]); o.w = pk2(v[6] * rsv * nwv[6], v[7] * rsv * nwv[7]);
                *(v4u*)(F.ycat + (size_t)(row0 + t) * MIXW + chg) = o;
            }
        }
        LDS_WAIT(); __syncthreads();
    }
}

enum Phase { PH_PRO = 0, PH_G1, PH_SSD_A, PH_SSD_B, PH_SSD_C, PH_G2, PH_G3, PH_ATT, PH_G4, PH_FIN, PH_N };
struct Args { const float* in[22]; float* out; unsigned char* ws; int ph_lo, ph_hi, li, pad; };
__global__ void __launch_bounds__(NWAVES * 64, 2) mega(Args args) {
    extern __shared__ __attribute__((aligned(16))) unsigned char lds[];
    Frame F;
    F.lds = (LAS unsigned char*)lds;
    F.MISC = (volatile LAS unsigned*)(F.lds + LDSCTL_OFF);
    F.tid = threadIdx.x; F.lane = F.tid & 63; F.wave = __builtin_amdgcn_readfirstlane(F.tid >> 6); F.G = gridDim.x;
    unsigned char* ws = args.ws;
    F.ctl = (unsigned*)(ws + WS_CTL);
#pragma unroll
    for (int i = 0; i < 22; ++i) F.in[i] = args.in[i];
    F.out = args.out;
    F.Wt_in0 = (bf16*)(ws + WS_WIN0); F.Wt_out0 = (bf16*)(ws + WS_WOUT0); F.Wt_in1 = (bf16*)(ws + WS_WIN1); F.Wt_out1 = (bf16*)(ws + WS_WOUT1);
    F.xb = (bf16*)(ws + WS_XB); F.proj0 = (bf16*)(ws + WS_PROJ0); F.ycat = (bf16*)(ws + WS_YCAT); F.h1b = F.xb; F.qkvg = F.proj0; F.ocat = F.ycat;
    F.dt = (float*)(ws + WS_DT); F.rstd0 = (float*)(ws + WS_RSTD0); F.ssq1 = (float*)(ws + WS_SSQ1); F.ssq2 = (float*)(ws + WS_SSQ2);
    if (F.tid < 64) ((LAS unsigned*)(F.lds + LDSCTL_OFF))[F.tid] = 0u;
    __syncthreads();
    const int lo = args.ph_lo, hi = args.ph_hi;
    XcdBarrier bar; bar.bar = F.ctl + CW_BAR + args.li * XCD_BAR_WORDS; bar.x = 0; bar.st = nullptr;
    if (hi - lo > 1) bar = xcd_barrier_post(F.ctl + CW_BAR + args.li * XCD_BAR_WORDS, F.MISC + 8);
#define IN(k) (lo <= (k) && (k) < hi)
#define SEAM(k) do { if (IN(k) && IN((k) + 1)) xcd_barrier(bar); } while (0)

    if (IN(PH_PRO)) { p0_prologue(F); }
    SEAM(PH_PRO);
    if (IN(PH_G1)) {
        pg8::Gemm g{F.xb, F.Wt_in0, M, N1, D}; pg8::StaticOrder S; S.init(M, N1, F.G, (int)blockIdx.x);
        pg8::EpiRowScaleBf16<1> E{F.proj0, N1, F.rstd0};
        pg8::gemm_phase<pg8::EpiRowScaleBf16<1>, pg8::StaticOrder, true, true>(F.lds, g, S, E);
    }
    SEAM(PH_G1);
    float* ytmp = (float*)(ws + WS_STATES); float* sgu_mu = (float*)(ws + WS_SGU_MU); float* sgu_rs = (float*)(ws + WS_SGU_RS);
    float* states = (float*)(ws + WS_STATES); float* cdec = (float*)(ws + WS_CDEC); bf16* prevb = (bf16*)(ws + WS_XB);
    if (IN(PH_SSD_A)) { ssd_phase_a(F, states, cdec); sgu_stats_phase(F, sgu_mu, sgu_rs); }
    SEAM(PH_SSD_A);
    if (IN(PH_SSD_B)) { ssd_phase_b(F, states, cdec, prevb); sgu_phase(F, sgu_mu, sgu_rs); }
    SEAM(PH_SSD_B);
    if (IN(PH_SSD_C)) { ssd_phase_c(F, prevb); }
    SEAM(PH_SSD_C);
    if (IN(PH_G2)) {
        pg8::Gemm g{F.ycat, F.Wt_out0, M, D, MIXW}; pg8::StaticOrder S; S.init(M, D, F.G, (int)blockIdx.x);
        pg8::EpiResid<true> E{F.in[I_X], F.out, F.h1b, F.ssq1, D};
        pg8::gemm_phase<pg8::EpiResid<true>, pg8::StaticOrder, false, true>(F.lds, g, S, E);
    }
    SEAM(PH_G2);
    if (IN(PH_G3)) {
        pg8::Gemm g{F.h1b, F.Wt_in1, M, ODD_IN, D}; pg8::StaticOrder S; S.init(M, ODD_IN, F.G, (int)blockIdx.x);
        pg8::EpiRowScaleBf16<8> E{F.qkvg, ODD_IN, F.ssq1};
        pg8::gemm_phase<pg8::EpiRowScaleBf16<8>, pg8::StaticOrder, true, true>(F.lds, g, S, E);
    }
    SEAM(PH_G3);
    if (IN(PH_ATT)) { attn_phase(F); }
    SEAM(PH_ATT);
    if (IN(PH_G4)) {
        pg8::Gemm g{F.ocat, F.Wt_out1, M, D, MIXW}; pg8::StaticOrder S; S.init(M, D, F.G, (int)blockIdx.x);
        pg8::EpiResid<false> E{F.out, F.out, nullptr, F.ssq2, D};
        pg8::gemm_phase<pg8::EpiResid<false>, pg8::StaticOrder, false, true>(F.lds, g, S, E);
    }
    SEAM(PH_G4);
    if (IN(PH_FIN)) { final_norm(F); }
#undef IN
#undef SEAM
}

__device__ __forceinline__ float block_sum256(float v, float* red) {
    v = wave_sum(v);
    __syncthreads();
    if ((threadIdx.x & 63) == 0) red[threadIdx.x >> 6] = v;
    __syncthreads();
    return red[0] + red[1] + red[2] + red[3];
}
__global__ __launch_bounds__(256) void k_ssd_naive(const bf16* __restrict__ proj0, const float* __restrict__ conv_w, const float* __restrict__ conv_b,
                                                  const float* __restrict__ dt, const float* __restrict__ a_log, const float* __restrict__ d_skip, float* y) {
    constexpr int TB = 32;
    __shared__ float xs_s[TB][64];
    __shared__ float B_s[TB][128];
    __shared__ float C_s[TB][128];
    __shared__ float dt_s[TB];
    const int b = blockIdx.y, hd = blockIdx.x, g = hd >> 2, tid = threadIdx.x;
    const int p = tid >> 2, nq = tid & 3;
    const float a = -__expf(a_log[hd]), Dk = d_skip[hd];
    float h[32];
#pragma unroll
    for (int i = 0; i < 32; ++i) h[i] = 0.f;
    for (int t0 = 0; t0 < S; t0 += TB) {
        for (int idx = tid; idx < TB * 320; idx += 256) {
            const int tt = idx / 320, cc = idx % 320;
            const int ch = cc < 64 ? hd * 64 + cc : (cc < 192 ? 2048 + g * 128 + (cc - 64) : 3072 + g * 128 + (cc - 192));
            const int t = t0 + tt;
            float acc = conv_b[ch];
#pragma unroll
            for (int k = 0; k < 4; ++k) { const int ts = t - 3 + k; if (ts >= 0) acc += conv_w[k * XBC_W + ch] * bf2f(proj0[(size_t)(b * S + ts) * N1 + C_XBC + ch]); }
            const float v = siluf_(acc);
            if (cc < 64) xs_s[tt][cc] = v; else if (cc < 192) B_s[tt][cc - 64] = v; else C_s[tt][cc - 192] = v;
        }
        if (tid < TB) dt_s[tid] = dt[(size_t)(b * S + t0 + tid) * 32 + hd];
        __syncthreads();
        for (int tt = 0; tt < TB; ++tt) {
            const float dtv = dt_s[tt], dA = __expf(dtv * a), xv = xs_s[tt][p], xd = dtv * xv;
            float acc = 0.f;
#pragma unroll
            for (int i = 0; i < 32; ++i) { const int n = i * 4 + nq; h[i] = h[i] * dA + xd * B_s[tt][n]; acc += C_s[tt][n] * h[i]; }
            acc += __shfl_xor(acc, 1); acc += __shfl_xor(acc, 2);
            if (nq == 0) y[(size_t)(b * S + t0 + tt) * 2048 + hd * 64 + p] = acc + Dk * xv;
        }
        __syncthreads();
    }
}
__global__ __launch_bounds__(256) void k_ssd_gate(const float* __restrict__ y, const bf16* __restrict__ proj0, const float* __restrict__ nw, bf16* ycat) {
    const int r = blockIdx.x, t = threadIdx.x;
    float v[8]; float ss = 0.f;
#pragma unroll
    for (int i = 0; i < 8; ++i) { const int ch = t * 8 + i; const float z = bf2f(proj0[(size_t)r * N1 + C_ZA + ch]); v[i] = y[(size_t)r * 2048 + ch] * siluf_(z); ss += v[i] * v[i]; }
#pragma unroll
    for (int o = 1; o < 32; o <<= 1) ss += __shfl_xor(ss, o);
    const float rs = rsqrtf(ss / 256.f + EPS);
#pragma unroll
    for (int i = 0; i < 8; ++i) { const int ch = t * 8 + i; ycat[(size_t)r * MIXW + ch] = f2bf(v[i] * rs * nw[ch]); }
}
__global__ __launch_bounds__(256) void k_sgu_stats(const bf16* __restrict__ proj0, float* mu, float* rs) {
    __shared__ float red[4];
    const int r = blockIdx.x, t = threadIdx.x;
    float v[8]; float s = 0.f;
#pragma unroll
    for (int i = 0; i < 8; ++i) { v[i] = geluf_(bf2f(proj0[(size_t)r * N1 + C_V + t + 256 * i])); s += v[i]; }
    const float mean = block_sum256(s, red) / 2048.f;
    float q = 0.f;
#pragma unroll
    for (int i = 0; i < 8; ++i) { const float d = v[i] - mean; q += d * d; }
    const float var = block_sum256(q, red) / 2048.f;
    if (t == 0) { mu[r] = mean; rs[r] = rsqrtf(var + EPS); }
}
__global__ __launch_bounds__(256) void k_sgu_naive(const bf16* __restrict__ proj0, const float* __restrict__ mu, const float* __restrict__ rs,
                                                  const float* __restrict__ ln_w, const float* __restrict__ ln_b, const float* __restrict__ ws,
                                                  const float* __restrict__ sb, bf16* ycat) {
    __shared__ float vln[128][64];
    const int g = blockIdx.x >> 1, half = blockIdx.x & 1, bn = blockIdx.y, tid = threadIdx.x;
    const int row0 = bn * 128;
    for (int idx = tid; idx < 128 * 64; idx += 256) {
        const int s = idx >> 6, c = idx & 63, ch = g * 128 + half * 64 + c, r = row0 + s;
        const float gv = geluf_(bf2f(proj0[(size_t)r * N1 + C_V + ch]));
        vln[s][c] = (gv - mu[r]) * rs[r] * ln_w[ch] + ln_b[ch];
    }
    __syncthreads();
    const int c = tid & 63, tq = tid >> 6, ch = g * 128 + half * 64 + c;
    for (int t = tq; t < 128; t += 4) {
        const float* wr = ws + ((size_t)g * 128 + t) * 128;
        float acc = 0.f;
        for (int s = 0; s <= t; ++s) acc += wr[s] * vln[s][c];
        acc += sb[g * 128 + t];
        const int r = row0 + t;
        const float u = geluf_(bf2f(proj0[(size_t)r * N1 + C_U + ch])), zb = bf2f(proj0[(size_t)r * N1 + C_ZB + ch]);
        ycat[(size_t)r * MIXW + 2048 + ch] = f2bf(u * acc * siluf_(zb));
    }
}
__global__ __launch_bounds__(128) void k_attn_naive(const bf16* __restrict__ qkvg, const float* __restrict__ lq1, const float* __restrict__ lk1,
                                                   const float* __restrict__ lq2, const float* __restrict__ lk2, const float* __restrict__ subw, bf16* ocat) {
    __shared__ float sc[2][2][S];
    const int w = threadIdx.x >> 6, lane = threadIdx.x & 63;
    const int q = blockIdx.x * 2 + w, hd = blockIdx.y, b = blockIdx.z;
    const size_t row = (size_t)b * S + q;
    float l1 = lq1[lane] * lk1[lane] + lq1[lane + 64] * lk1[lane + 64], l2 = lq2[lane] * lk2[lane] + lq2[lane + 64] * lk2[lane + 64];
    l1 = wave_sum(l1); l2 = wave_sum(l2);
    const float lam = __expf(l1) - __expf(l2) + LAMBDA_INIT;
    const float scale = 0.08838834764831845f;
    const unsigned qa = *(const unsigned*)(qkvg + row * ODD_IN + hd * 256 + 2 * lane);
    const unsigned qb = *(const unsigned*)(qkvg + row * ODD_IN + hd * 256 + 128 + 2 * lane);
    const float q1x = __uint_as_float(qa << 16), q1y = __uint_as_float(qa & 0xffff0000u), q2x = __uint_as_float(qb << 16), q2y = __uint_as_float(qb & 0xffff0000u);
    float m0 = -INFINITY, m1 = -INFINITY;
    for (int key = 0; key <= q; ++key) {
        const size_t kr = ((size_t)b * S + key) * ODD_IN + 4096 + hd * 256;
        const unsigned ka = *(const unsigned*)(qkvg + kr + 2 * lane), kb = *(const unsigned*)(qkvg + kr + 128 + 2 * lane);
        float s0 = q1x * __uint_as_float(ka << 16) + q1y * __uint_as_float(ka & 0xffff0000u);
        float s1 = q2x * __uint_as_float(kb << 16) + q2y * __uint_as_float(kb & 0xffff0000u);
        s0 = wave_sum(s0) * scale; s1 = wave_sum(s1) * scale;
        if (lane == 0) { sc[w][0][key] = s0; sc[w][1][key] = s1; }
        m0 = fmaxf(m0, s0); m1 = fmaxf(m1, s1);
    }
    __syncthreads();
    float e0 = 0.f, e1 = 0.f;
    for (int key = lane; key <= q; key += 64) { const float p0 = __expf(sc[w][0][key] - m0), p1 = __expf(sc[w][1][key] - m1); sc[w][0][key] = p0; sc[w][1][key] = p1; e0 += p0; e1 += p1; }
    e0 = wave_sum(e0); e1 = wave_sum(e1);
    __syncthreads();
    const float i0 = 1.f / e0, i1 = lam / e1;
    float o[4] = {0.f, 0.f, 0.f, 0.f};
    for (int key = 0; key <= q; ++key) {
        const float a = sc[w][0][key] * i0 - sc[w][1][key] * i1;
        const uint2 vv = *(const uint2*)(qkvg + ((size_t)b * S + key) * ODD_IN + 8192 + hd * 256 + 4 * lane);
        o[0] += a * __uint_as_float(vv.x << 16); o[1] += a * __uint_as_float(vv.x & 0xffff0000u);
        o[2] += a * __uint_as_float(vv.y << 16); o[3] += a * __uint_as_float(vv.y & 0xffff0000u);
    }
    float ss = o[0] * o[0] + o[1] * o[1] + o[2] * o[2] + o[3] * o[3];
    ss = wave_sum(ss);
    const float rs = rsqrtf(ss / 256.f + EPS) * (1.f - LAMBDA_INIT);
#pragma unroll
    for (int i = 0; i < 4; ++i) {
        const int dv = 4 * lane + i;
        const float gt = bf2f(qkvg[row * ODD_IN + 12288 + hd * 256 + dv]);
        ocat[row * MIXW + hd * 256 + dv] = f2bf(o[i] * rs * subw[dv] * siluf_(gt));
    }
}

extern "C" void kernel_launch(void* const* d_in, const int* in_sizes, int n_in, void* d_out, int out_size, void* d_ws, size_t ws_size, hipStream_t stream) {
    static int grid = 0;
    if (grid == 0) {
        if (n_in != 22 || ws_size < WS_END || out_size != M * D) { fprintf(stderr, "kernel_launch: unexpected n_in %d / out_size %d / ws_size %zu (< %zu)\n", n_in, out_size, ws_size, (size_t)WS_END); grid = -1; return; }
        int dev = 0, cus = 0, per_cu = 0;
        if (hipGetDevice(&dev) != hipSuccess || hipDeviceGetAttribute(&cus, hipDeviceAttributeMultiprocessorCount, dev) != hipSuccess) { fprintf(stderr, "kernel_launch: device query failed\n"); grid = -1; return; }
        if (hipFuncSetAttribute((const void*)mega, hipFuncAttributeMaxDynamicSharedMemorySize, LDS_BYTES) != hipSuccess) { fprintf(stderr, "kernel_launch: hipFuncSetAttribute failed\n"); grid = -1; return; }
        if (hipOccupancyMaxActiveBlocksPerMultiprocessor(&per_cu, (const void*)mega, NWAVES * 64, LDS_BYTES) != hipSuccess || per_cu < 1) { fprintf(stderr, "kernel_launch: occupancy query says %d blocks/CU\n", per_cu); (void)hipGetLastError(); grid = -1; return; }
        if (cus != 256) { fprintf(stderr, "kernel_launch: built for 256 CUs, device has %d\n", cus); grid = -1; return; }
        grid = cus;
    }
    if (grid < 0) return;
    const float* in[22]; for (int i = 0; i < 22; ++i) in[i] = (const float*)d_in[i];
    float* out = (float*)d_out; unsigned char* ws = (unsigned char*)d_ws;
    bf16* proj0 = (bf16*)(ws + WS_PROJ0); float* ytmp = (float*)(ws + WS_STATES); bf16* ycat = (bf16*)(ws + WS_YCAT);
    float* dt = (float*)(ws + WS_DT); float* mu = (float*)(ws + WS_SGU_MU); float* rs = (float*)(ws + WS_SGU_RS);
    bf16* qkvg = proj0; bf16* ocat = ycat;
    (void)hipMemsetAsync(ws + WS_CTL, 0, CTL_ZERO_BYTES, stream);
    Args a{};
    for (int i = 0; i < 22; ++i) a.in[i] = in[i];
    a.out = out; a.ws = ws;
    auto launch = [&](int lo, int hi, int li) { a.ph_lo = lo; a.ph_hi = hi; a.li = li; hipLaunchKernelGGL(mega, dim3(grid), dim3(NWAVES * 64), LDS_BYTES, stream, a); };
    launch(PH_PRO, PH_N, 0);
}
```

Measured before the change: 1.775 ms.

## Restage attention K/V loads into four smaller LDS buffers and drop dead naive paths

```diff
diff --git a/kernel.hip b/kernel.hip
--- a/kernel.hip
+++ b/kernel.hip
@@ -325,6 +325,9 @@
 }
 
 
+__device__ __forceinline__ int lane_id() { int l; asm volatile("v_mbcnt_lo_u32_b32 %0, -1, 0\n\tv_mbcnt_hi_u32_b32 %0, -1, %0" : "=v"(l)); return l; }
+#define F_LANE lane_id()
+#define F_TID (F.wave * 64 + lane_id())
 constexpr int NWAVES = 8;
 constexpr int LDS_BYTES = 163840;
 constexpr int LDSCTL_OFF = LDS_BYTES - 256;
@@ -332,7 +335,7 @@
     LAS unsigned char* lds;
     volatile LAS unsigned* MISC;
     unsigned* ctl;
-    int tid, lane, wave, G;
+    int wave, G;
     const float* in[22]; float* out;
     bf16 *Wt_in0, *Wt_out0, *Wt_in1, *Wt_out1, *xb, *proj0, *ycat, *h1b, *qkvg, *ocat;
     float *dt, *rstd0, *ssq1, *ssq2;
@@ -352,6 +355,7 @@
     LDS_WAIT(); asm volatile("" ::: "memory");
 }
 __device__ __forceinline__ void p0_prologue(Frame& F) {
+    const int lane0 = F_LANE, tid0 = F.wave * 64 + lane0;
     {
         LAS float* scr = (LAS float*)(F.lds + F.wave * 16384);
         const int gw = (int)blockIdx.x * NWAVES + F.wave, NGW = F.G * NWAVES;
@@ -360,10 +364,10 @@
         const float* nw = F.in[I_NORMW];
         for (int it = gw; it < NITEMS; it += NGW) {
             int r = it;
-            if (r < I_A) { p0_transpose_item(F.in[I_WIN0], EVEN_IN, D, F.Wt_in0, N1 / 32, 6144, 32, nw, scr, r, F.lane); continue; } r -= I_A;
-            if (r < I_B) { p0_transpose_item(F.in[I_WOUT0], D, MIXW, F.Wt_out0, D / 32, 1 << 30, 0, nullptr, scr, r, F.lane); continue; } r -= I_B;
-            if (r < I_C) { p0_transpose_item(F.in[I_WIN1], ODD_IN, D, F.Wt_in1, ODD_IN / 32, 1 << 30, 0, nw + D, scr, r, F.lane); continue; } r -= I_C;
-            p0_transpose_item(F.in[I_WOUT1], D, MIXW, F.Wt_out1, D / 32, 1 << 30, 0, nullptr, scr, r, F.lane);
+            if (r < I_A) { p0_transpose_item(F.in[I_WIN0], EVEN_IN, D, F.Wt_in0, N1 / 32, 6144, 32, nw, scr, r, lane0); continue; } r -= I_A;
+            if (r < I_B) { p0_transpose_item(F.in[I_WOUT0], D, MIXW, F.Wt_out0, D / 32, 1 << 30, 0, nullptr, scr, r, lane0); continue; } r -= I_B;
+            if (r < I_C) { p0_transpose_item(F.in[I_WIN1], ODD_IN, D, F.Wt_in1, ODD_IN / 32, 1 << 30, 0, nw + D, scr, r, lane0); continue; } r -= I_C;
+            p0_transpose_item(F.in[I_WOUT1], D, MIXW, F.Wt_out1, D / 32, 1 << 30, 0, nullptr, scr, r, lane0);
         }
     }
     __syncthreads();
@@ -374,19 +378,19 @@
     for (int blk = blockIdx.x; blk < M / 32; blk += F.G) {
         for (int i = 0; i < 4; ++i) {
             const int rl = F.wave * 4 + i, row = blk * 32 + rl;
-            const GAS f32x4* xr = (const GAS f32x4*)(x + (size_t)row * D) + F.lane;
+            const GAS f32x4* xr = (const GAS f32x4*)(x + (size_t)row * D) + lane0;
             f32x4 v[8]; float ss = 0.f;
 #pragma unroll
             for (int j = 0; j < 8; ++j) { v[j] = xr[64 * j]; ss += (v[j][0] * v[j][0] + v[j][1] * v[j][1]) + (v[j][2] * v[j][2] + v[j][3] * v[j][3]); }
             ss = wave_sum(ss);
             const float rstd = rsqrtf(ss * (1.0f / D) + EPS);
-            if (F.lane == 0) { F.rstd0[row] = rstd; rst[rl] = rstd; }
-            GAS v2u* o8 = (GAS v2u*)(F.xb + (size_t)row * D) + F.lane;
-#pragma unroll
-            for (int j = 0; j < 8; ++j) { v2u w; w.x = pk2(v[j][0], v[j][1]); w.y = pk2(v[j][2], v[j][3]); o8[64 * j] = w; *(LAS v2u*)(tile + rl * TROW + (64 * j + F.lane) * 8) = w; }
-        }
-        LDS_WAIT(); __syncthreads();
-        const int r32 = F.lane & 31, hi = F.lane >> 5;
+            if (lane0 == 0) { F.rstd0[row] = rstd; rst[rl] = rstd; }
+            GAS v2u* o8 = (GAS v2u*)(F.xb + (size_t)row * D) + lane0;
+#pragma unroll
+            for (int j = 0; j < 8; ++j) { v2u w; w.x = pk2(v[j][0], v[j][1]); w.y = pk2(v[j][2], v[j][3]); o8[64 * j] = w; *(LAS v2u*)(tile + rl * TROW + (64 * j + lane0) * 8) = w; }
+        }
+        LDS_WAIT(); __syncthreads();
+        const int r32 = lane0 & 31, hi = lane0 >> 5;
         f32x16 acc = {};
         for (int ks = 0; ks < 16; ++ks) {
             const int k0 = 256 * F.wave + 16 * ks + 8 * hi;
@@ -402,7 +406,7 @@
 #pragma unroll
         for (int r = 0; r < 16; ++r) { const int row = (r & 3) + 8 * (r >> 2) + 4 * hi; red[(F.wave * 32 + row) * 33 + r32] = acc[r]; }
         LDS_WAIT(); __syncthreads();
-        for (int idx = F.tid; idx < 1024; idx += NWAVES * 64) {
+        for (int idx = tid0; idx < 1024; idx += NWAVES * 64) {
             const int row = idx >> 5, h = idx & 31; float s = 0.f;
 #pragma unroll
             for (int w = 0; w < 8; ++w) s += red[(w * 32 + row) * 33 + h];
@@ -413,9 +417,10 @@
 }
 __device__ __forceinline__ void final_norm(Frame& F) {
     const int gw = (int)blockIdx.x * NWAVES + F.wave, NGW = F.G * NWAVES;
-    const GAS f32x4* fw = (const GAS f32x4*)F.in[I_FW] + F.lane;
+    const int lane0 = F_LANE;
+    const GAS f32x4* fw = (const GAS f32x4*)F.in[I_FW] + lane0;
     for (int row = gw; row < M; row += NGW) {
-        GAS f32x4* o = (GAS f32x4*)(F.out + (size_t)row * D) + F.lane;
+        GAS f32x4* o = (GAS f32x4*)(F.out + (size_t)row * D) + lane0;
         const f32x4 a = *(const f32x4*)(F.ssq2 + (size_t)row * 8), b = *(const f32x4*)(F.ssq2 + (size_t)row * 8 + 4);
         const float rs = rsqrtf((((a[0] + a[1]) + (a[2] + a[3])) + ((b[0] + b[1]) + (b[2] + b[3]))) * (1.0f / D) + EPS);
         f32x4 v[8];
@@ -427,165 +432,16 @@
 }
 
 
-__device__ __forceinline__ float half_sum256(float v, LAS float* red, int t) {
-    v = wave_sum(v);
-    __syncthreads();
-    if ((t & 63) == 0) red[t >> 6] = v;
-    __syncthreads();
-    return red[0] + red[1] + red[2] + red[3];
-}
-__device__ __forceinline__ void ph_ssd_naive(Frame& F, float* y) {
-    constexpr int TB = 32;
-    const int half = F.tid >> 8, tid = F.tid & 255;
-    LAS float* xs_s = (LAS float*)(F.lds + half * 49152); LAS float* B_s = xs_s + TB * 64; LAS float* C_s = B_s + TB * 128; LAS float* dt_s = C_s + TB * 128;
-    const bf16* proj0 = F.proj0; const float* conv_w = F.in[I_CONVW]; const float* conv_b = F.in[I_CONVB];
-    for (int vb0 = (int)blockIdx.x * 2; vb0 < 128; vb0 += F.G * 2) {
-        const int vb = vb0 + half, b = vb >> 5, hd = vb & 31, g = hd >> 2;
-        const int p = tid >> 2, nq = tid & 3;
-        const float a = -__expf(F.in[I_ALOG][hd]), Dk = F.in[I_DSKIP][hd];
-        float h[32];
-#pragma unroll
-        for (int i = 0; i < 32; ++i) h[i] = 0.f;
-        for (int t0 = 0; t0 < S; t0 += TB) {
-            for (int idx = tid; idx < TB * 320; idx += 256) {
-                const int tt = idx / 320, cc = idx % 320;
-                const int ch = cc < 64 ? hd * 64 + cc : (cc < 192 ? 2048 + g * 128 + (cc - 64) : 3072 + g * 128 + (cc - 192));
-                const int t = t0 + tt;
-                float acc = conv_b[ch];
-#pragma unroll
-                for (int k = 0; k < 4; ++k) { const int ts = t - 3 + k; if (ts >= 0) acc += conv_w[k * XBC_W + ch] * bf2f(proj0[(size_t)(b * S + ts) * N1 + C_XBC + ch]); }
-                const float v = siluf_(acc);
-                if (cc < 64) xs_s[tt * 64 + cc] = v; else if (cc < 192) B_s[tt * 128 + cc - 64] = v; else C_s[tt * 128 + cc - 192] = v;
-            }
-            if (tid < TB) dt_s[tid] = F.dt[(size_t)(b * S + t0 + tid) * 32 + hd];
-            __syncthreads();
-            for (int tt = 0; tt < TB; ++tt) {
-                const float dtv = dt_s[tt], dA = __expf(dtv * a), xv = xs_s[tt * 64 + p], xd = dtv * xv;
-                float acc = 0.f;
-#pragma unroll
-                for (int i = 0; i < 32; ++i) { const int n = i * 4 + nq; h[i] = h[i] * dA + xd * B_s[tt * 128 + n]; acc += C_s[tt * 128 + n] * h[i]; }
-                acc += __shfl_xor(acc, 1); acc += __shfl_xor(acc, 2);
-                if (nq == 0) y[(size_t)(b * S + t0 + tt) * 2048 + hd * 64 + p] = acc + Dk * xv;
-            }
-            __syncthreads();
-        }
-    }
-}
-__device__ __forceinline__ void ph_sgu_stats_naive(Frame& F, float* mu, float* rs) {
-    const int half = F.tid >> 8, t = F.tid & 255;
-    LAS float* red = (LAS float*)(F.lds + 131072) + half * 4;
-    for (int r0 = (int)blockIdx.x * 2; r0 < M; r0 += F.G * 2) {
-        const int r = r0 + half;
-        float v[8]; float s = 0.f;
-#pragma unroll
-        for (int i = 0; i < 8; ++i) { v[i] = geluf_(bf2f(F.proj0[(size_t)r * N1 + C_V + t + 256 * i])); s += v[i]; }
-        const float mean = half_sum256(s, red, t) / 2048.f;
-        float q = 0.f;
-#pragma unroll
-        for (int i = 0; i < 8; ++i) { const float d = v[i] - mean; q += d * d; }
-        const float var = half_sum256(q, red, t) / 2048.f;
-        if (t == 0) { mu[r] = mean; rs[r] = rsqrtf(var + EPS); }
-    }
-}
-__device__ __forceinline__ void ph_ssd_gate_naive(Frame& F, const float* y) {
-    const int half = F.tid >> 8, t = F.tid & 255; const float* nw = F.in[I_SSDNW];
-    for (int r0 = (int)blockIdx.x * 2; r0 < M; r0 += F.G * 2) {
-        const int r = r0 + half;
-        float v[8]; float ss = 0.f;
-#pragma unroll
-        for (int i = 0; i < 8; ++i) { const int ch = t * 8 + i; const float z = bf2f(F.proj0[(size_t)r * N1 + C_ZA + ch]); v[i] = y[(size_t)r * 2048 + ch] * siluf_(z); ss += v[i] * v[i]; }
-#pragma unroll
-        for (int o = 1; o < 32; o <<= 1) ss += __shfl_xor(ss, o);
-        const float rsv = rsqrtf(ss / 256.f + EPS);
-#pragma unroll
-        for (int i = 0; i < 8; ++i) { const int ch = t * 8 + i; F.ycat[(size_t)r * MIXW + ch] = f2bf(v[i] * rsv * nw[ch]); }
-    }
-}
-__device__ __forceinline__ void ph_sgu_naive(Frame& F, const float* mu, const float* rs) {
-    const int half = F.tid >> 8, tid = F.tid & 255;
-    LAS float* vln = (LAS float*)(F.lds + half * 32768);
-    const float* ln_w = F.in[I_LNW]; const float* ln_b = F.in[I_LNB]; const float* wsg = F.in[I_SGUWS]; const float* sb = F.in[I_SGUB];
-    for (int vb0 = (int)blockIdx.x * 2; vb0 < 32 * 64; vb0 += F.G * 2) {
-        const int vb = vb0 + half, bx = vb & 31, bn = vb >> 5, g = bx >> 1, hf = bx & 1, row0 = bn * 128;
-        for (int idx = tid; idx < 128 * 64; idx += 256) {
-            const int s = idx >> 6, c = idx & 63, ch = g * 128 + hf * 64 + c, r = row0 + s;
-            const float gv = geluf_(bf2f(F.proj0[(size_t)r * N1 + C_V + ch]));
-            vln[s * 64 + c] = (gv - mu[r]) * rs[r] * ln_w[ch] + ln_b[ch];
-        }
-        __syncthreads();
-        const int c = tid & 63, tq = tid >> 6, ch = g * 128 + hf * 64 + c;
-        for (int t = tq; t < 128; t += 4) {
-            const float* wr = wsg + ((size_t)g * 128 + t) * 128;
-            float acc = 0.f;
-            for (int s = 0; s <= t; ++s) acc += wr[s] * vln[s * 64 + c];
-            acc += sb[g * 128 + t];
-            const int r = row0 + t;
-            const float u = geluf_(bf2f(F.proj0[(size_t)r * N1 + C_U + ch])), zb = bf2f(F.proj0[(size_t)r * N1 + C_ZB + ch]);
-            F.ycat[(size_t)r * MIXW + 2048 + ch] = f2bf(u * acc * siluf_(zb));
-        }
-        __syncthreads();
-    }
-}
-__device__ __forceinline__ void ph_attn_naive(Frame& F) {
-    const int w = F.wave, lane = F.lane;
-    LAS float* sc0 = (LAS float*)(F.lds + w * 16384); LAS float* sc1 = sc0 + S;
-    const bf16* qkvg = F.qkvg; const float* lq1 = F.in[I_LQ1]; const float* lk1 = F.in[I_LK1]; const float* lq2 = F.in[I_LQ2]; const float* lk2 = F.in[I_LK2]; const float* subw = F.in[I_SUBW];
-    float l1 = lq1[lane] * lk1[lane] + lq1[lane + 64] * lk1[lane + 64], l2 = lq2[lane] * lk2[lane] + lq2[lane + 64] * lk2[lane + 64];
-    l1 = wave_sum(l1); l2 = wave_sum(l2);
-    const float lam = __expf(l1) - __expf(l2) + LAMBDA_INIT;
-    const float scale = 0.08838834764831845f;
-    for (int vb = (int)blockIdx.x; vb < (S / 8) * 16 * NB; vb += F.G) {
-        const int qg = vb % (S / 8), hd = (vb / (S / 8)) & 15, b = vb / ((S / 8) * 16);
-        const int q = qg * 8 + w;
-        const size_t row = (size_t)b * S + q;
-        const unsigned qa = *(const unsigned*)(qkvg + row * ODD_IN + hd * 256 + 2 * lane);
-        const unsigned qb = *(const unsigned*)(qkvg + row * ODD_IN + hd * 256 + 128 + 2 * lane);
-        const float q1x = __uint_as_float(qa << 16), q1y = __uint_as_float(qa & 0xffff0000u), q2x = __uint_as_float(qb << 16), q2y = __uint_as_float(qb & 0xffff0000u);
-        float m0 = -INFINITY, m1 = -INFINITY;
-        for (int key = 0; key <= q; ++key) {
-            const size_t kr = ((size_t)b * S + key) * ODD_IN + 4096 + hd * 256;
-            const unsigned ka = *(const unsigned*)(qkvg + kr + 2 * lane), kb = *(const unsigned*)(qkvg + kr + 128 + 2 * lane);
-            float s0 = q1x * __uint_as_float(ka << 16) + q1y * __uint_as_float(ka & 0xffff0000u);
-            float s1 = q2x * __uint_as_float(kb << 16) + q2y * __uint_as_float(kb & 0xffff0000u);
-            s0 = wave_sum(s0) * scale; s1 = wave_sum(s1) * scale;
-            if (lane == 0) { sc0[key] = s0; sc1[key] = s1; }
-            m0 = fmaxf(m0, s0); m1 = fmaxf(m1, s1);
-        }
-        LDS_WAIT();
-        float e0 = 0.f, e1 = 0.f;
-        for (int key = lane; key <= q; key += 64) { const float p0 = __expf(sc0[key] - m0), p1 = __expf(sc1[key] - m1); sc0[key] = p0; sc1[key] = p1; e0 += p0; e1 += p1; }
-        e0 = wave_sum(e0); e1 = wave_sum(e1);
-        LDS_WAIT();
-        const float i0 = 1.f / e0, i1 = lam / e1;
-        float o[4] = {0.f, 0.f, 0.f, 0.f};
-        for (int key = 0; key <= q; ++key) {
-            const float a = sc0[key] * i0 - sc1[key] * i1;
-            const uint2 vv = *(const uint2*)(qkvg + ((size_t)b * S + key) * ODD_IN + 8192 + hd * 256 + 4 * lane);
-            o[0] += a * __uint_as_float(vv.x << 16); o[1] += a * __uint_as_float(vv.x & 0xffff0000u);
-            o[2] += a * __uint_as_float(vv.y << 16); o[3] += a * __uint_as_float(vv.y & 0xffff0000u);
-        }
-        float ss = o[0] * o[0] + o[1] * o[1] + o[2] * o[2] + o[3] * o[3];
-        ss = wave_sum(ss);
-        const float rsv = rsqrtf(ss / 256.f + EPS) * (1.f - LAMBDA_INIT);
-#pragma unroll
-        for (int i = 0; i < 4; ++i) {
-            const int dv = 4 * lane + i;
-            const float gt = bf2f(qkvg[row * ODD_IN + 12288 + hd * 256 + dv]);
-            F.ocat[row * MIXW + hd * 256 + dv] = f2bf(o[i] * rsv * subw[dv] * siluf_(gt));
-        }
-        LDS_WAIT();
-    }
-}
-
-
 namespace att {
-constexpr int STAGE = 65536, KOFF = 16384, VOFF = 32768;
+constexpr int STAGE = 32768, KOFF = 8192, VOFF = 16384, NSTG = 4;
 constexpr float CEXP = 0.08838834764831845f * 1.4426950408889634f;
 typedef short v4i16_t __attribute__((ext_vector_type(4)));
 __device__ __forceinline__ v4i16_t vtr(LAS unsigned char* p) { return __builtin_amdgcn_ds_read_tr16_b64_v4i16((LAS v4i16_t*)p); }
 __device__ __forceinline__ float swap_max(float v) { auto rr = __builtin_amdgcn_permlane32_swap(__float_as_uint(v), __float_as_uint(v), false, false); return fmaxf(__uint_as_float(rr[0]), __uint_as_float(rr[1])); }
 __device__ __forceinline__ float swap_sum(float v) { auto rr = __builtin_amdgcn_permlane32_swap(__float_as_uint(v), __float_as_uint(v), false, false); return __uint_as_float(rr[0]) + __uint_as_float(rr[1]); }
 __device__ __forceinline__ int crow(int r, int hi) { return (r & 3) + 8 * (r >> 2) + 4 * hi; }
+__device__ __forceinline__ void glds16(const void* gsrc, unsigned lds_dst) { unsigned keep;
+    asm volatile("s_mov_b32 %0, m0\n\ts_mov_b32 m0, %2\n\ts_nop 0\n\tglobal_load_lds_dwordx4 %1, off\n\ts_mov_b32 m0, %0" : "=&s"(keep) : "v"(gsrc), "s"(lds_dst) : "memory"); }
 }
 __device__ __forceinline__ void attn_phase(Frame& F) {
     using namespace att;
@@ -597,12 +453,10 @@
         const int bh = vu >> 2, s4 = vu & 3, b = bh >> 4, h = bh & 15;
         for (int ui = 0; ui < 4; ++ui) {
             const int qb = ui == 0 ? 15 - s4 : (ui == 1 ? 11 - s4 : (ui == 2 ? 4 + s4 : s4));
-            const int q0 = qb * 128, NT = (q0 + 128) / 64, rb = q0 / 32 + sb;
-            int lane = F.lane; asm volatile("" : "+v"(lane));
+            const int q0 = qb * 128, NH = (q0 + 128) / 32, rb = q0 / 32 + sb;
+            const int lane = F_LANE;
             const int r32 = lane & 31, hi = lane >> 5;
-            unsigned koff[2];
-#pragma unroll
-            for (int i = 0; i < 2; ++i) { const int key = 8 * w + 4 * i + (lane >> 4), p = lane & 15, c = p ^ (key & 15); koff[i] = (unsigned)(key * ODD_IN + c * 8); }
+            const unsigned koff = (unsigned)((4 * w + (lane >> 4)) * ODD_IN + (((lane & 15) ^ ((4 * w + (lane >> 4)) & 15)) * 8));
             const unsigned voff0 = (unsigned)((lane >> 2) * ODD_IN + 32 * w + 8 * (lane & 3));
             const int kq = 4 * hi + ((lane & 15) >> 2);
             const int kbase = map * KOFF + r32 * 256, kswz = r32 & 15;
@@ -613,31 +467,40 @@
             { const bf16* qp = qkvg + ((size_t)b * S + q0 + 32 * sb + r32) * ODD_IN + h * 256 + map * 128 + 8 * hi;
 #pragma unroll
               for (int ks = 0; ks < 8; ++ks) qf[ks] = *(const bf16x8*)(qp + 16 * ks); }
+            asm volatile("s_waitcnt vmcnt(0)" ::: "memory");
+#pragma unroll
+            for (int ks = 0; ks < 8; ++ks) asm volatile("" : "+v"(qf[ks]));
             f32x16 O[8];
 #pragma unroll
             for (int i = 0; i < 8; ++i) O[i] = (f32x16){};
             float m = -1e30f, l = 0.f;
-#define ATT_ISSUE(t, st) do { const size_t _ro = (size_t)(t) * 64 * ODD_IN; \
-                _Pragma("unroll") for (int _i = 0; _i < 2; ++_i) { \
-                    __builtin_amdgcn_global_load_lds((const unsigned*)(kg + _ro + koff[_i]), (LAS unsigned*)(lds + (st) * STAGE + (2 * w + _i) * 1024), 16, 0, 0); \
-                    __builtin_amdgcn_global_load_lds((const unsigned*)(kg + _ro + 128 + koff[_i]), (LAS unsigned*)(lds + (st) * STAGE + KOFF + (2 * w + _i) * 1024), 16, 0, 0); } \
-                _Pragma("unroll") for (int _i = 0; _i < 4; ++_i) \
-                    __builtin_amdgcn_global_load_lds((const unsigned*)(vg + _ro + voff0 + (size_t)_i * 16 * ODD_IN), (LAS unsigned*)(lds + (st) * STAGE + VOFF + (4 * w + _i) * 1024), 16, 0, 0); } while (0)
-            ATT_ISSUE(0, 0);
-            for (int t = 0; t < NT; ++t) {
-                asm volatile("s_waitcnt vmcnt(0)" ::: "memory"); __syncthreads();
-                if (t + 1 < NT) ATT_ISSUE(t + 1, (t + 1) & 1);
-                LAS unsigned char* st = lds + (t & 1) * STAGE;
-#pragma unroll
-                for (int kh = 0; kh < 2; ++kh) {
-                    const int hidx = 2 * t + kh;
+            const unsigned lds0 = (unsigned)(uintptr_t)lds;
+#define ATT_ISSUE(i_) do { const size_t _ro = (size_t)(i_) * 32 * ODD_IN; const unsigned _sb = lds0 + (unsigned)(((i_) & (NSTG - 1)) * STAGE); \
+                glds16(kg + _ro + koff, (unsigned)__builtin_amdgcn_readfirstlane(_sb + w * 1024)); \
+                glds16(kg + _ro + 128 + koff, (unsigned)__builtin_amdgcn_readfirstlane(_sb + KOFF + w * 1024)); \
+                glds16(vg + _ro + voff0, (unsigned)__builtin_amdgcn_readfirstlane(_sb + VOFF + (2 * w) * 1024)); \
+                glds16(vg + _ro + voff0 + (size_t)16 * ODD_IN, (unsigned)__builtin_amdgcn_readfirstlane(_sb + VOFF + (2 * w + 1) * 1024)); } while (0)
+            ATT_ISSUE(0); ATT_ISSUE(1); ATT_ISSUE(2);
+            for (int hidx = 0; hidx < NH; ++hidx) {
+                if (hidx + 2 < NH) asm volatile("s_waitcnt vmcnt(8)" ::: "memory"); else if (hidx + 1 < NH) asm volatile("s_waitcnt vmcnt(4)" ::: "memory"); else asm volatile("s_waitcnt vmcnt(0)" ::: "memory");
+                asm volatile("s_waitcnt lgkmcnt(0)" ::: "memory"); __builtin_amdgcn_s_barrier(); asm volatile("" ::: "memory");
+                if (hidx + 3 < NH) ATT_ISSUE(hidx + 3);
+                LAS unsigned char* st = lds + (hidx & (NSTG - 1)) * STAGE;
+                {
                     if (hidx <= rb) {
                         f32x16 p = (f32x16){};
-#pragma unroll
-                        for (int ks = 0; ks < 8; ++ks) {
-                            const bf16x8 kf = *(const LAS bf16x8*)(st + kbase + kh * 8192 + (((2 * ks + hi) ^ kswz) << 4));
-                            p = __builtin_amdgcn_mfma_f32_32x32x16_bf16(kf, qf[ks], p, 0, 0, 0);
-                        }
+                        bf16x8 kf[8];
+#pragma unroll
+                        for (int ks = 0; ks < 8; ++ks) kf[ks] = *(const LAS bf16x8*)(st + kbase + (((2 * ks + hi) ^ kswz) << 4));
+                        __builtin_amdgcn_sched_barrier(0);
+#pragma unroll
+                        for (int ks = 0; ks < 8; ++ks) p = __builtin_amdgcn_mfma_f32_32x32x16_bf16(kf[ks], qf[ks], p, 0, 0, 0);
+#define ATT_VLOAD(dst, vp_, b0) _Pragma("unroll") for (int _b = 0; _b < 4; ++_b) { dst[_b][0] = vtr((vp_) + ((b0) + _b) * 2048); dst[_b][1] = vtr((vp_) + ((b0) + _b) * 2048 + 8 * 64); }
+#define ATT_VFRAG(src, i) ((bf16x8){src[i][0][0], src[i][0][1], src[i][0][2], src[i][0][3], src[i][1][0], src[i][1][1], src[i][1][2], src[i][1][3]})
+                        LAS unsigned char* vp0 = st + vbase;
+                        att::v4i16_t va[4][2];
+                        ATT_VLOAD(va, vp0, 0);
+                        __builtin_amdgcn_sched_barrier(0);
                         if (hidx == rb) {
 #pragma unroll
                             for (int r = 0; r < 16; ++r) if (crow(r, hi) > r32) p[r] = -INFINITY;
@@ -646,15 +509,15 @@
 #pragma unroll
                         for (int r = 1; r < 16; ++r) tm = fmaxf(tm, p[r]);
                         tm = swap_max(tm);
-                        const float mn = fmaxf(m, tm);
-                        if (__any(mn > m)) {
+                        if (__any((tm - m) * CEXP > 8.0f)) {
+                            const float mn = fmaxf(m, tm);
                             const float al = __builtin_amdgcn_exp2f((m - mn) * CEXP);
                             l *= al;
 #pragma unroll
                             for (int i = 0; i < 8; ++i) O[i] = O[i] * al;
+                            m = mn;
                         }
-                        m = mn;
-                        const float mc = -mn * CEXP;
+                        const float mc = -m * CEXP;
                         float ls = 0.f;
 #pragma unroll
                         for (int r = 0; r < 16; ++r) { p[r] = __builtin_amdgcn_exp2f(__builtin_fmaf(p[r], CEXP, mc)); ls += p[r]; }
@@ -663,16 +526,26 @@
                         pw0.x = pk2(p[0], p[1]); pw0.y = pk2(p[2], p[3]); pw0.z = pk2(p[4], p[5]); pw0.w = pk2(p[6], p[7]);
                         pw1.x = pk2(p[8], p[9]); pw1.y = pk2(p[10], p[11]); pw1.z = pk2(p[12], p[13]); pw1.w = pk2(p[14], p[15]);
                         const bf16x8 pf0 = __builtin_bit_cast(bf16x8, pw0), pf1 = __builtin_bit_cast(bf16x8, pw1);
-#pragma unroll
-                        for (int s2 = 0; s2 < 2; ++s2) {
-#pragma unroll
-                            for (int blk = 0; blk < 8; ++blk) {
-                                LAS unsigned char* vp = st + vbase + blk * 4096 + (32 * kh + 16 * s2) * 64;
-                                const v4i16_t lo = vtr(vp), hi4 = vtr(vp + 8 * 64);
-                                const bf16x8 vf = (bf16x8){lo[0], lo[1], lo[2], lo[3], hi4[0], hi4[1], hi4[2], hi4[3]};
-                                O[blk] = __builtin_amdgcn_mfma_f32_32x32x16_bf16(vf, s2 == 0 ? pf0 : pf1, O[blk], 0, 0, 0);
-                            }
+                        __builtin_amdgcn_sched_barrier(0);
+                        { att::v4i16_t vb2[4][2];
+                          ATT_VLOAD(vb2, vp0, 4);
+#pragma unroll
+                          for (int blk = 0; blk < 4; ++blk) O[blk] = __builtin_amdgcn_mfma_f32_32x32x16_bf16(ATT_VFRAG(va, blk), pf0, O[blk], 0, 0, 0);
+                          __builtin_amdgcn_sched_barrier(0);
+                          ATT_VLOAD(va, vp0 + 16 * 64, 0);
+#pragma unroll
+                          for (int blk = 0; blk < 4; ++blk) O[4 + blk] = __builtin_amdgcn_mfma_f32_32x32x16_bf16(ATT_VFRAG(vb2, blk), pf0, O[4 + blk], 0, 0, 0);
+                          __builtin_amdgcn_sched_barrier(0);
+                          ATT_VLOAD(vb2, vp0 + 16 * 64, 4);
+#pragma unroll
+                          for (int blk = 0; blk < 4; ++blk) O[blk] = __builtin_amdgcn_mfma_f32_32x32x16_bf16(ATT_VFRAG(va, blk), pf1, O[blk], 0, 0, 0);
+                          __builtin_amdgcn_sched_barrier(0);
+#pragma unroll
+                          for (int blk = 0; blk < 4; ++blk) O[4 + blk] = __builtin_amdgcn_mfma_f32_32x32x16_bf16(ATT_VFRAG(vb2, blk), pf1, O[4 + blk], 0, 0, 0);
                         }
+#undef ATT_VLOAD
+#undef ATT_VFRAG
+                        __builtin_amdgcn_sched_barrier(0);
                     }
                 }
             }
@@ -745,7 +618,7 @@
     f[4] = __uint_as_float(r.z << 16); f[5] = __uint_as_float(r.z & 0xffff0000u); f[6] = __uint_as_float(r.w << 16); f[7] = __uint_as_float(r.w & 0xffff0000u);
 }
 __device__ __forceinline__ void sgu_stats_phase(Frame& F, float* mu, float* rs) {
-    const int gw = (int)blockIdx.x * NWAVES + F.wave, NGW = F.G * NWAVES, lane = F.lane;
+    const int gw = (int)blockIdx.x * NWAVES + F.wave, NGW = F.G * NWAVES, lane = F_LANE;
     for (int row = gw; row < M; row += NGW) {
         const v4u* vp = (const v4u*)(F.proj0 + (size_t)row * N1 + C_V) + lane;
         float g[32]; float sm = 0.f;
@@ -762,7 +635,7 @@
     }
 }
 __device__ __forceinline__ void sgu_phase(Frame& F, const float* mu, const float* rs) {
-    const int tid = F.tid, lane = F.lane, w = F.wave, r32 = lane & 31, hi = lane >> 5;
+    const int lane = F_LANE, tid = F.wave * 64 + lane, w = F.wave, r32 = lane & 31, hi = lane >> 5;
     LAS unsigned char* lds = F.lds;
     LAS unsigned char* VIMG = lds;
     LAS float* MT = (LAS float*)(lds + 32768);
@@ -836,7 +709,7 @@
 constexpr int XIMG = 0, BIMG = 65536, CIMG = 98304, CSOFF = 135168, DTOFF = CSOFF + 2048, YT = 65536, YT_PITCH = 528;
 __device__ __forceinline__ void dt_scan(Frame& F, int row0, int g) {
     if (F.wave < 4) {
-        const int hl = F.wave, hg = 4 * g + hl, lane = F.lane, t0 = 2 * lane;
+        const int hl = F.wave, hg = 4 * g + hl, lane = F_LANE, t0 = 2 * lane;
         LAS float* CS = (LAS float*)(F.lds + CSOFF) + hl * 128; LAS float* DTS = (LAS float*)(F.lds + DTOFF) + hl * 128;
         const float a = -__expf(F.in[I_ALOG][hg]);
         const float d0 = F.dt[(size_t)(row0 + t0) * 32 + hg], d1 = F.dt[(size_t)(row0 + t0 + 1) * 32 + hg];
@@ -848,7 +721,7 @@
 }
 template <bool WITH_C, class Sink>
 __device__ __forceinline__ void conv_tile(Frame& F, int row0, int g, bool has_halo, const Sink& sink) {
-    const int chunk = F.lane, seg = F.wave;
+    const int chunk = F_LANE, seg = F.wave;
     if (!WITH_C && chunk >= 48) return;
     const int ch = chunk < 32 ? g * 256 + chunk * 8 : (chunk < 48 ? 2048 + g * 128 + (chunk - 32) * 8 : 3072 + g * 128 + (chunk - 48) * 8);
     const float* cw = F.in[I_CONVW] + ch; const float* cb = F.in[I_CONVB] + ch;
@@ -880,14 +753,14 @@
 }
 __device__ __forceinline__ void ssd_phase_a(Frame& F, float* states, float* cdec) {
     using namespace ssd;
-    const int lane = F.lane, w = F.wave, r32 = lane & 31, hi = lane >> 5;
+    const int lane = F_LANE, w = F.wave, r32 = lane & 31, hi = lane >> 5;
     LAS unsigned char* lds = F.lds;
     for (int item = (int)blockIdx.x; item < NB * 16 * 8; item += F.G) {
         const int g = item & 7, c = (item >> 3) & 15, b = item >> 7, row0 = b * S + c * 128;
         dt_scan(F, row0, g);
         LDS_WAIT(); __syncthreads();
         { LAS float* CS = (LAS float*)(lds + CSOFF); LAS float* DTS = (LAS float*)(lds + DTOFF);
-          if (F.tid < 4) cdec[(b * 16 + c) * 32 + 4 * g + F.tid] = __expf(CS[F.tid * 128 + 127]);
+          if (w == 0 && lane < 4) cdec[(b * 16 + c) * 32 + 4 * g + lane] = __expf(CS[lane * 128 + 127]);
           const bool isx = lane < 32; const int hl = isx ? (lane >> 3) : 0;
           const int abase = isx ? (XIMG + (lane >> 2) * 8192 + (lane & 3) * 16) : (BIMG + ((lane - 32) >> 2) * 8192 + ((lane - 32) & 3) * 16);
           const float csend = CS[hl * 128 + 127];
@@ -922,7 +795,7 @@
     }
 }
 __device__ __forceinline__ void ssd_phase_b(Frame& F, const float* states, const float* cdec, bf16* prev) {
-    for (int gid = (int)blockIdx.x * (NWAVES * 64) + F.tid; gid < NB * 32 * 64 * 16; gid += F.G * NWAVES * 64) {
+    for (int gid = (int)blockIdx.x * (NWAVES * 64) + F_TID; gid < NB * 32 * 64 * 16; gid += F.G * NWAVES * 64) {
         const int nck = gid & 15, p = (gid >> 4) & 63, hg = (gid >> 10) & 31, b = gid >> 15;
         f32x4 h0 = {0.f, 0.f, 0.f, 0.f}, h1 = {0.f, 0.f, 0.f, 0.f};
 #pragma unroll 5
@@ -938,7 +811,7 @@
 }
 __device__ __forceinline__ void ssd_phase_c(Frame& F, const bf16* prev) {
     using namespace ssd;
-    const int lane = F.lane, w = F.wave, tid = F.tid, r32 = lane & 31, hi = lane >> 5;
+    const int lane = F_LANE, w = F.wave, tid = w * 64 + lane, r32 = lane & 31, hi = lane >> 5;
     LAS unsigned char* lds = F.lds;
     const float* dsk = F.in[I_DSKIP]; const float* nw = F.in[I_SSDNW];
     for (int item = (int)blockIdx.x; item < NB * 16 * 8; item += F.G) {
@@ -1063,7 +936,7 @@
     Frame F;
     F.lds = (LAS unsigned char*)lds;
     F.MISC = (volatile LAS unsigned*)(F.lds + LDSCTL_OFF);
-    F.tid = threadIdx.x; F.lane = F.tid & 63; F.wave = __builtin_amdgcn_readfirstlane(F.tid >> 6); F.G = gridDim.x;
+    F.wave = __builtin_amdgcn_readfirstlane((int)threadIdx.x >> 6); F.G = gridDim.x;
     unsigned char* ws = args.ws;
     F.ctl = (unsigned*)(ws + WS_CTL);
 #pragma unroll
@@ -1072,7 +945,7 @@
     F.Wt_in0 = (bf16*)(ws + WS_WIN0); F.Wt_out0 = (bf16*)(ws + WS_WOUT0); F.Wt_in1 = (bf16*)(ws + WS_WIN1); F.Wt_out1 = (bf16*)(ws + WS_WOUT1);
     F.xb = (bf16*)(ws + WS_XB); F.proj0 = (bf16*)(ws + WS_PROJ0); F.ycat = (bf16*)(ws + WS_YCAT); F.h1b = F.xb; F.qkvg = F.proj0; F.ocat = F.ycat;
     F.dt = (float*)(ws + WS_DT); F.rstd0 = (float*)(ws + WS_RSTD0); F.ssq1 = (float*)(ws + WS_SSQ1); F.ssq2 = (float*)(ws + WS_SSQ2);
-    if (F.tid < 64) ((LAS unsigned*)(F.lds + LDSCTL_OFF))[F.tid] = 0u;
+    if (threadIdx.x < 64) ((LAS unsigned*)(F.lds + LDSCTL_OFF))[threadIdx.x] = 0u;
     __syncthreads();
     const int lo = args.ph_lo, hi = args.ph_hi;
     XcdBarrier bar; bar.bar = F.ctl + CW_BAR + args.li * XCD_BAR_WORDS; bar.x = 0; bar.st = nullptr;
@@ -1088,7 +961,7 @@
         pg8::gemm_phase<pg8::EpiRowScaleBf16<1>, pg8::StaticOrder, true, true>(F.lds, g, S, E);
     }
     SEAM(PH_G1);
-    float* ytmp = (float*)(ws + WS_STATES); float* sgu_mu = (float*)(ws + WS_SGU_MU); float* sgu_rs = (float*)(ws + WS_SGU_RS);
+    float* sgu_mu = (float*)(ws + WS_SGU_MU); float* sgu_rs = (float*)(ws + WS_SGU_RS);
     float* states = (float*)(ws + WS_STATES); float* cdec = (float*)(ws + WS_CDEC); bf16* prevb = (bf16*)(ws + WS_XB);
     if (IN(PH_SSD_A)) { ssd_phase_a(F, states, cdec); sgu_stats_phase(F, sgu_mu, sgu_rs); }
     SEAM(PH_SSD_A);
@@ -1121,144 +994,6 @@
 #undef SEAM
 }
 
-__device__ __forceinline__ float block_sum256(float v, float* red) {
-    v = wave_sum(v);
-    __syncthreads();
-    if ((threadIdx.x & 63) == 0) red[threadIdx.x >> 6] = v;
-    __syncthreads();
-    return red[0] + red[1] + red[2] + red[3];
-}
-__global__ __launch_bounds__(256) void k_ssd_naive(const bf16* __restrict__ proj0, const float* __restrict__ conv_w, const float* __restrict__ conv_b,
-                                                  const float* __restrict__ dt, const float* __restrict__ a_log, const float* __restrict__ d_skip, float* y) {
-    constexpr int TB = 32;
-    __shared__ float xs_s[TB][64];
-    __shared__ float B_s[TB][128];
-    __shared__ float C_s[TB][128];
-    __shared__ float dt_s[TB];
-    const int b = blockIdx.y, hd = blockIdx.x, g = hd >> 2, tid = threadIdx.x;
-    const int p = tid >> 2, nq = tid & 3;
-    const float a = -__expf(a_log[hd]), Dk = d_skip[hd];
-    float h[32];
-#pragma unroll
-    for (int i = 0; i < 32; ++i) h[i] = 0.f;
-    for (int t0 = 0; t0 < S; t0 += TB) {
-        for (int idx = tid; idx < TB * 320; idx += 256) {
-            const int tt = idx / 320, cc = idx % 320;
-            const int ch = cc < 64 ? hd * 64 + cc : (cc < 192 ? 2048 + g * 128 + (cc - 64) : 3072 + g * 128 + (cc - 192));
-            const int t = t0 + tt;
-            float acc = conv_b[ch];
-#pragma unroll
-            for (int k = 0; k < 4; ++k) { const int ts = t - 3 + k; if (ts >= 0) acc += conv_w[k * XBC_W + ch] * bf2f(proj0[(size_t)(b * S + ts) * N1 + C_XBC + ch]); }
-            const float v = siluf_(acc);
-            if (cc < 64) xs_s[tt][cc] = v; else if (cc < 192) B_s[tt][cc - 64] = v; else C_s[tt][cc - 192] = v;
-        }
-        if (tid < TB) dt_s[tid] = dt[(size_t)(b * S + t0 + tid) * 32 + hd];
-        __syncthreads();
-        for (int tt = 0; tt < TB; ++tt) {
-            const float dtv = dt_s[tt], dA = __expf(dtv * a), xv = xs_s[tt][p], xd = dtv * xv;
-            float acc = 0.f;
-#pragma unroll
-            for (int i = 0; i < 32; ++i) { const int n = i * 4 + nq; h[i] = h[i] * dA + xd * B_s[tt][n]; acc += C_s[tt][n] * h[i]; }
-            acc += __shfl_xor(acc, 1); acc += __shfl_xor(acc, 2);
-            if (nq == 0) y[(size_t)(b * S + t0 + tt) * 2048 + hd * 64 + p] = acc + Dk * xv;
-        }
-        __syncthreads();
-    }
-}
-__global__ __launch_bounds__(256) void k_ssd_gate(const float* __restrict__ y, const bf16* __restrict__ proj0, const float* __restrict__ nw, bf16* ycat) {
-    const int r = blockIdx.x, t = threadIdx.x;
-    float v[8]; float ss = 0.f;
-#pragma unroll
-    for (int i = 0; i < 8; ++i) { const int ch = t * 8 + i; const float z = bf2f(proj0[(size_t)r * N1 + C_ZA + ch]); v[i] = y[(size_t)r * 2048 + ch] * siluf_(z); ss += v[i] * v[i]; }
-#pragma unroll
-    for (int o = 1; o < 32; o <<= 1) ss += __shfl_xor(ss, o);
-    const float rs = rsqrtf(ss / 256.f + EPS);
-#pragma unroll
-    for (int i = 0; i < 8; ++i) { const int ch = t * 8 + i; ycat[(size_t)r * MIXW + ch] = f2bf(v[i] * rs * nw[ch]); }
-}
-__global__ __launch_bounds__(256) void k_sgu_stats(const bf16* __restrict__ proj0, float* mu, float* rs) {
-    __shared__ float red[4];
-    const int r = blockIdx.x, t = threadIdx.x;
-    float v[8]; float s = 0.f;
-#pragma unroll
-    for (int i = 0; i < 8; ++i) { v[i] = geluf_(bf2f(proj0[(size_t)r * N1 + C_V + t + 256 * i])); s += v[i]; }
-    const float mean = block_sum256(s, red) / 2048.f;
-    float q = 0.f;
-#pragma unroll
-    for (int i = 0; i < 8; ++i) { const float d = v[i] - mean; q += d * d; }
-    const float var = block_sum256(q, red) / 2048.f;
-    if (t == 0) { mu[r] = mean; rs[r] = rsqrtf(var + EPS); }
-}
-__global__ __launch_bounds__(256) void k_sgu_naive(const bf16* __restrict__ proj0, const float* __restrict__ mu, const float* __restrict__ rs,
-                                                  const float* __restrict__ ln_w, const float* __restrict__ ln_b, const float* __restrict__ ws,
-                                                  const float* __restrict__ sb, bf16* ycat) {
-    __shared__ float vln[128][64];
-    const int g = blockIdx.x >> 1, half = blockIdx.x & 1, bn = blockIdx.y, tid = threadIdx.x;
-    const int row0 = bn * 128;
-    for (int idx = tid; idx < 128 * 64; idx += 256) {
-        const int s = idx >> 6, c = idx & 63, ch = g * 128 + half * 64 + c, r = row0 + s;
-        const float gv = geluf_(bf2f(proj0[(size_t)r * N1 + C_V + ch]));
-        vln[s][c] = (gv - mu[r]) * rs[r] * ln_w[ch] + ln_b[ch];
-    }
-    __syncthreads();
-    const int c = tid & 63, tq = tid >> 6, ch = g * 128 + half * 64 + c;
-    for (int t = tq; t < 128; t += 4) {
-        const float* wr = ws + ((size_t)g * 128 + t) * 128;
-        float acc = 0.f;
-        for (int s = 0; s <= t; ++s) acc += wr[s] * vln[s][c];
-        acc += sb[g * 128 + t];
-        const int r = row0 + t;
-        const float u = geluf_(bf2f(proj0[(size_t)r * N1 + C_U + ch])), zb = bf2f(proj0[(size_t)r * N1 + C_ZB + ch]);
-        ycat[(size_t)r * MIXW + 2048 + ch] = f2bf(u * acc * siluf_(zb));
-    }
-}
-__global__ __launch_bounds__(128) void k_attn_naive(const bf16* __restrict__ qkvg, const float* __restrict__ lq1, const float* __restrict__ lk1,
-                                                   const float* __restrict__ lq2, const float* __restrict__ lk2, const float* __restrict__ subw, bf16* ocat) {
-    __shared__ float sc[2][2][S];
-    const int w = threadIdx.x >> 6, lane = threadIdx.x & 63;
-    const int q = blockIdx.x * 2 + w, hd = blockIdx.y, b = blockIdx.z;
-    const size_t row = (size_t)b * S + q;
-    float l1 = lq1[lane] * lk1[lane] + lq1[lane + 64] * lk1[lane + 64], l2 = lq2[lane] * lk2[lane] + lq2[lane + 64] * lk2[lane + 64];
-    l1 = wave_sum(l1); l2 = wave_sum(l2);
-    const float lam = __expf(l1) - __expf(l2) + LAMBDA_INIT;
-    const float scale = 0.08838834764831845f;
-    const unsigned qa = *(const unsigned*)(qkvg + row * ODD_IN + hd * 256 + 2 * lane);
-    const unsigned qb = *(const unsigned*)(qkvg + row * ODD_IN + hd * 256 + 128 + 2 * lane);
-    const float q1x = __uint_as_float(qa << 16), q1y = __uint_as_float(qa & 0xffff0000u), q2x = __uint_as_float(qb << 16), q2y = __uint_as_float(qb & 0xffff0000u);
-    float m0 = -INFINITY, m1 = -INFINITY;
-    for (int key = 0; key <= q; ++key) {
-        const size_t kr = ((size_t)b * S + key) * ODD_IN + 4096 + hd * 256;
-        const unsigned ka = *(const unsigned*)(qkvg + kr + 2 * lane), kb = *(const unsigned*)(qkvg + kr + 128 + 2 * lane);
-        float s0 = q1x * __uint_as_float(ka << 16) + q1y * __uint_as_float(ka & 0xffff0000u);
-        float s1 = q2x * __uint_as_float(kb << 16) + q2y * __uint_as_float(kb & 0xffff0000u);
-        s0 = wave_sum(s0) * scale; s1 = wave_sum(s1) * scale;
-        if (lane == 0) { sc[w][0][key] = s0; sc[w][1][key] = s1; }
-        m0 = fmaxf(m0, s0); m1 = fmaxf(m1, s1);
-    }
-    __syncthreads();
-    float e0 = 0.f, e1 = 0.f;
-    for (int key = lane; key <= q; key += 64) { const float p0 = __expf(sc[w][0][key] - m0), p1 = __expf(sc[w][1][key] - m1); sc[w][0][key] = p0; sc[w][1][key] = p1; e0 += p0; e1 += p1; }
-    e0 = wave_sum(e0); e1 = wave_sum(e1);
-    __syncthreads();
-    const float i0 = 1.f / e0, i1 = lam / e1;
-    float o[4] = {0.f, 0.f, 0.f, 0.f};
-    for (int key = 0; key <= q; ++key) {
-        const float a = sc[w][0][key] * i0 - sc[w][1][key] * i1;
-        const uint2 vv = *(const uint2*)(qkvg + ((size_t)b * S + key) * ODD_IN + 8192 + hd * 256 + 4 * lane);
-        o[0] += a * __uint_as_float(vv.x << 16); o[1] += a * __uint_as_float(vv.x & 0xffff0000u);
-        o[2] += a * __uint_as_float(vv.y << 16); o[3] += a * __uint_as_float(vv.y & 0xffff0000u);
-    }
-    float ss = o[0] * o[0] + o[1] * o[1] + o[2] * o[2] + o[3] * o[3];
-    ss = wave_sum(ss);
-    const float rs = rsqrtf(ss / 256.f + EPS) * (1.f - LAMBDA_INIT);
-#pragma unroll
-    for (int i = 0; i < 4; ++i) {
-        const int dv = 4 * lane + i;
-        const float gt = bf2f(qkvg[row * ODD_IN + 12288 + hd * 256 + dv]);
-        ocat[row * MIXW + hd * 256 + dv] = f2bf(o[i] * rs * subw[dv] * siluf_(gt));
-    }
-}
-
 extern "C" void kernel_launch(void* const* d_in, const int* in_sizes, int n_in, void* d_out, int out_size, void* d_ws, size_t ws_size, hipStream_t stream) {
     static int grid = 0;
     if (grid == 0) {
@@ -1273,13 +1008,16 @@
     if (grid < 0) return;
     const float* in[22]; for (int i = 0; i < 22; ++i) in[i] = (const float*)d_in[i];
     float* out = (float*)d_out; unsigned char* ws = (unsigned char*)d_ws;
-    bf16* proj0 = (bf16*)(ws + WS_PROJ0); float* ytmp = (float*)(ws + WS_STATES); bf16* ycat = (bf16*)(ws + WS_YCAT);
-    float* dt = (float*)(ws + WS_DT); float* mu = (float*)(ws + WS_SGU_MU); float* rs = (float*)(ws + WS_SGU_RS);
-    bf16* qkvg = proj0; bf16* ocat = ycat;
     (void)hipMemsetAsync(ws + WS_CTL, 0, CTL_ZERO_BYTES, stream);
     Args a{};
     for (int i = 0; i < 22; ++i) a.in[i] = in[i];
     a.out = out; a.ws = ws;
     auto launch = [&](int lo, int hi, int li) { a.ph_lo = lo; a.ph_hi = hi; a.li = li; hipLaunchKernelGGL(mega, dim3(grid), dim3(NWAVES * 64), LDS_BYTES, stream, a); };
     launch(PH_PRO, PH_N, 0);
-}
+#if defined(EXTRA_LO)
+    launch(EXTRA_LO, EXTRA_HI, 1);
+#endif
+#if defined(EXTRA2_LO)
+    launch(EXTRA2_LO, EXTRA2_HI, 2);
+#endif
+}
```

New measurement: 1.699 ms. -4.3%, faster.
